# Performance work log

Hardware: AMD Instinct MI355X
Metric: run time of the kernel (lower is better)

Reference implementation:

```python
"""Hybrid decoder block: DSA-style indexer-selected sparse attention and RWKV-7 time mixing run
in parallel on one shared pre-RMSNorm input. Both branches come from a single combined input
projection, are merged by per-channel sigmoid gates (Griffin style) and then pass through one
output projection. A pre-RMSNorm SwiGLU channel mixer follows.

Inputs: x (BATCH, SEQ, D_MODEL) float32; per-layer parameters stacked on a leading DEPTH axis;
rel_bias (REL_BUCKETS, ATTN_HEADS) is one T5 relative-position table shared by all layers.
Output: (BATCH, SEQ, D_MODEL).
"""
import math
import jax, jax.numpy as jnp
from jax import lax
import numpy as np

D_MODEL = 1024
BATCH = 8
SEQ = 4096
DEPTH = 1

ATTN_HEADS = 8
ATTN_HEAD_DIM = 64
ATTN_WIDTH = ATTN_HEADS * ATTN_HEAD_DIM
IDX_HEADS = 8
IDX_DIM = 64
TOPK_MAX = 256
Q_BLOCK = 128
REL_BUCKETS = 32
REL_MAX_DISTANCE = 128
RWKV_HEADS = 8
RWKV_HEAD_DIM = 64
RWKV_WIDTH = RWKV_HEADS * RWKV_HEAD_DIM
DECAY_LORA = 64
AAA_LORA = 64
GATE_LORA = 160
FFN_HIDDEN = ((8 * D_MODEL + 3 * 256 - 1) // (3 * 256)) * 256

RMS_EPS = 1e-6
GN_EPS = 64e-5

ATTN_SPLITS = (ATTN_WIDTH, ATTN_WIDTH, ATTN_WIDTH, IDX_HEADS * IDX_DIM, IDX_DIM, IDX_HEADS)
RWKV_SPLITS = (RWKV_WIDTH, RWKV_WIDTH, RWKV_WIDTH, DECAY_LORA, AAA_LORA, GATE_LORA)
ATTN_IN = sum(ATTN_SPLITS)
RWKV_IN = sum(RWKV_SPLITS)
GATE_IN = 2 * D_MODEL
IN_WIDTH = ATTN_IN + RWKV_IN + GATE_IN


def _split(z, sizes):
    return jnp.split(z, [int(o) for o in np.cumsum(sizes)[:-1]], axis=-1)


def _rms_norm(x, gain):
    xf = x.astype(jnp.float32)
    y = xf * lax.rsqrt(jnp.mean(xf * xf, axis=-1, keepdims=True) + RMS_EPS)
    return (y * gain.astype(jnp.float32)).astype(x.dtype)


def _t5_bucket(dist):
    max_exact = REL_BUCKETS // 2
    d = jnp.maximum(dist, 0)
    log_ratio = jnp.log(jnp.maximum(d, 1).astype(jnp.float32) / max_exact) / math.log(REL_MAX_DISTANCE / max_exact)
    large = jnp.minimum(max_exact + (log_ratio * (REL_BUCKETS - max_exact)).astype(jnp.int32), REL_BUCKETS - 1)
    return jnp.where(d < max_exact, d, large)


def _sparse_attention(q, k, v, q_idx, k_idx, w_idx, rel_bias, topk):
    B, S, H, Dh = q.shape
    f32 = jnp.float32
    n_blocks = S // Q_BLOCK
    key_pos = jnp.arange(S, dtype=jnp.int32)
    batch_ix = jnp.arange(B)[:, None, None]
    k_idx32 = k_idx.astype(f32)
    rel_bias32 = rel_bias.astype(f32)
    scale = Dh ** -0.5

    def block(i):
        start = i * Q_BLOCK
        qb = lax.dynamic_slice_in_dim(q, start, Q_BLOCK, axis=1)
        qib = lax.dynamic_slice_in_dim(q_idx, start, Q_BLOCK, axis=1).astype(f32)
        wib = lax.dynamic_slice_in_dim(w_idx, start, Q_BLOCK, axis=1).astype(f32)
        q_pos = start + jnp.arange(Q_BLOCK, dtype=jnp.int32)
        head_scores = jax.nn.relu(jnp.einsum('bqhd,bsd->bqhs', qib, k_idx32) * IDX_DIM ** -0.5)
        scores = jnp.einsum('bqhs,bqh->bqs', head_scores, wib) * IDX_HEADS ** -0.5
        causal = key_pos[None, :] <= q_pos[:, None]
        scores = jnp.where(causal[None], scores, -jnp.inf)
        _, sel = lax.top_k(scores, topk)
        valid = sel <= q_pos[None, :, None]
        k_sel = k[batch_ix, sel]
        v_sel = v[batch_ix, sel]
        logits = jnp.einsum('bqhd,bqkhd->bhqk', qb, k_sel).astype(f32) * scale
        bias = rel_bias32[_t5_bucket(q_pos[None, :, None] - sel)]
        logits = logits + jnp.transpose(bias, (0, 3, 1, 2))
        logits = jnp.where(valid[:, None], logits, -jnp.inf)
        probs = jax.nn.softmax(logits, axis=-1).astype(v.dtype)
        return jnp.einsum('bhqk,bqkhd->bqhd', probs, v_sel)

    out = lax.map(block, jnp.arange(n_blocks, dtype=jnp.int32))
    return jnp.moveaxis(out, 0, 1).reshape(B, S, H * Dh)


def _rwkv7_time_mix(z, mu, w0, w2, a0, a2, g2, k_k, k_a, r_k, ln_w, ln_b):
    B, S, _ = z.shape
    H, N = RWKV_HEADS, RWKV_HEAD_DIM
    f32 = jnp.float32
    z = z.astype(f32)
    z_prev = jnp.pad(z, ((0, 0), (1, 0), (0, 0)))[:, :-1]
    z = z + mu * (z_prev - z)
    r, k, v, w_lo, a_lo, g_lo = _split(z, RWKV_SPLITS)
    w = -jax.nn.softplus(-(w0 + jnp.tanh(w_lo) @ w2)) - 0.5
    a = jax.nn.sigmoid(a0 + a_lo @ a2)
    g = jax.nn.sigmoid(g_lo) @ g2
    kk = (k * k_k).reshape(B, S, H, N)
    kk = kk / jnp.maximum(jnp.sqrt(jnp.sum(kk * kk, axis=-1, keepdims=True)), 1e-12)
    k = k * (1.0 + (a - 1.0) * k_a)

    def heads(t):
        return t.reshape(B, S, H, N)

    r_h, k_h, v_h, a_h = heads(r), heads(k), heads(v), heads(a)
    decay = jnp.exp(-jnp.exp(heads(w)))
    b_h = kk * a_h

    def step(state, inp):
        r_t, d_t, k_t, v_t, kk_t, b_t = inp
        s_a = jnp.einsum('bhvk,bhk->bhv', state, -kk_t)
        state = state * d_t[:, :, None, :] + s_a[..., None] * b_t[:, :, None, :] + v_t[..., None] * k_t[:, :, None, :]
        return state, jnp.einsum('bhvk,bhk->bhv', state, r_t)

    xs = tuple(jnp.moveaxis(t, 1, 0) for t in (r_h, decay, k_h, v_h, kk, b_h))
    _, y = lax.scan(step, jnp.zeros((B, H, N, N), f32), xs)
    y = jnp.moveaxis(y, 0, 1)
    mean = jnp.mean(y, axis=-1, keepdims=True)
    var = jnp.mean(jnp.square(y - mean), axis=-1, keepdims=True)
    y = ((y - mean) * lax.rsqrt(var + GN_EPS)).reshape(B, S, RWKV_WIDTH) * ln_w + ln_b
    bonus = jnp.sum(r_h * k_h * r_k, axis=-1, keepdims=True) * v_h
    y = y + bonus.reshape(B, S, RWKV_WIDTH)
    return y * g


def setup_inputs(seed: int = 0) -> dict:
    key = jax.random.key(seed)
    ks = jax.random.split(key, 24)
    L = DEPTH

    def nrm(k, shape, scale):
        return jax.random.normal(k, shape, jnp.float32) * scale

    return {
        'x': nrm(ks[0], (BATCH, SEQ, D_MODEL), 1.0),
        'mix_norm': 1.0 + nrm(ks[1], (L, D_MODEL), 0.02),
        'w_in': nrm(ks[2], (L, D_MODEL, IN_WIDTH), D_MODEL ** -0.5),
        'attn_q_norm': 1.0 + nrm(ks[3], (L, ATTN_HEAD_DIM), 0.02),
        'attn_k_norm': 1.0 + nrm(ks[4], (L, ATTN_HEAD_DIM), 0.02),
        'rel_bias': nrm(ks[5], (REL_BUCKETS, ATTN_HEADS), 0.5),
        'rwkv_mu': jax.random.uniform(ks[6], (L, RWKV_IN), jnp.float32, 0.0, 1.0),
        'rwkv_w0': nrm(ks[7], (L, RWKV_WIDTH), 0.5),
        'rwkv_w2': nrm(ks[8], (L, DECAY_LORA, RWKV_WIDTH), 0.1),
        'rwkv_a0': nrm(ks[9], (L, RWKV_WIDTH), 0.1),
        'rwkv_a2': nrm(ks[10], (L, AAA_LORA, RWKV_WIDTH), 0.1),
        'rwkv_g2': nrm(ks[11], (L, GATE_LORA, RWKV_WIDTH), GATE_LORA ** -0.5),
        'rwkv_k_k': 0.85 + nrm(ks[12], (L, RWKV_WIDTH), 0.02),
        'rwkv_k_a': 1.0 + nrm(ks[13], (L, RWKV_WIDTH), 0.02),
        'rwkv_r_k': nrm(ks[14], (L, RWKV_HEADS, RWKV_HEAD_DIM), 0.1),
        'rwkv_ln_w': 1.0 + nrm(ks[15], (L, RWKV_WIDTH), 0.02),
        'rwkv_ln_b': nrm(ks[16], (L, RWKV_WIDTH), 0.02),
        'w_branch_attn': nrm(ks[17], (L, ATTN_WIDTH, D_MODEL), ATTN_WIDTH ** -0.5),
        'w_branch_rwkv': nrm(ks[18], (L, RWKV_WIDTH, D_MODEL), RWKV_WIDTH ** -0.5),
        'w_out': nrm(ks[19], (L, D_MODEL, D_MODEL), D_MODEL ** -0.5),
        'ffn_norm': 1.0 + nrm(ks[20], (L, D_MODEL), 0.02),
        'w_gate_up': nrm(ks[21], (L, D_MODEL, 2 * FFN_HIDDEN), D_MODEL ** -0.5),
        'w_down': nrm(ks[22], (L, FFN_HIDDEN, D_MODEL), FFN_HIDDEN ** -0.5),
    }


def reference(x, mix_norm, w_in, attn_q_norm, attn_k_norm, rel_bias, rwkv_mu, rwkv_w0, rwkv_w2,
              rwkv_a0, rwkv_a2, rwkv_g2, rwkv_k_k, rwkv_k_a, rwkv_r_k, rwkv_ln_w, rwkv_ln_b,
              w_branch_attn, w_branch_rwkv, w_out, ffn_norm, w_gate_up, w_down):
    B, S, _ = x.shape
    topk = min(TOPK_MAX, S // 4)
    h = x
    for l in range(DEPTH):
        xn = _rms_norm(h, mix_norm[l])
        proj = xn @ w_in[l]
        attn_cols, rwkv_cols, gate_cols = _split(proj, (ATTN_IN, RWKV_IN, GATE_IN))
        q, k, v, q_idx, k_idx, w_idx = _split(attn_cols, ATTN_SPLITS)
        q = _rms_norm(q.reshape(B, S, ATTN_HEADS, ATTN_HEAD_DIM), attn_q_norm[l])
        k = _rms_norm(k.reshape(B, S, ATTN_HEADS, ATTN_HEAD_DIM), attn_k_norm[l])
        v = v.reshape(B, S, ATTN_HEADS, ATTN_HEAD_DIM)
        y_attn = _sparse_attention(q, k, v, q_idx.reshape(B, S, IDX_HEADS, IDX_DIM), k_idx, w_idx,
                                   rel_bias, topk)
        y_rwkv = _rwkv7_time_mix(rwkv_cols, rwkv_mu[l], rwkv_w0[l], rwkv_w2[l], rwkv_a0[l], rwkv_a2[l],
                                 rwkv_g2[l], rwkv_k_k[l], rwkv_k_a[l], rwkv_r_k[l], rwkv_ln_w[l],
                                 rwkv_ln_b[l]).astype(x.dtype)
        gate_attn, gate_rwkv = _split(gate_cols, (D_MODEL, D_MODEL))
        merged = (jax.nn.sigmoid(gate_attn) * (y_attn @ w_branch_attn[l])
                  + jax.nn.sigmoid(gate_rwkv) * (y_rwkv @ w_branch_rwkv[l]))
        h = h + merged @ w_out[l]
        hn = _rms_norm(h, ffn_norm[l])
        gate, up = _split(hn @ w_gate_up[l], (FFN_HIDDEN, FFN_HIDDEN))
        h = h + (jax.nn.silu(gate) * up) @ w_down[l]
    return h
```

## Files before the change

kernel.hip:

```cpp
#include <hip/hip_runtime.h>
#include <cstdio>
#include <cstdint>
namespace pg8 {
#define PG8_LAS __attribute__((address_space(3)))
typedef unsigned short bf16_t;
typedef short bf16x8 __attribute__((ext_vector_type(8)));
typedef float f32x4 __attribute__((ext_vector_type(4)));
typedef unsigned u32x4 __attribute__((ext_vector_type(4)));
constexpr int BM = 256, BK = 64, HALF = 128, HTB = HALF * BK * 2  , STAGE_BYTES = 8 * HTB, NXCD = 8, WGM = 8;

__host__ __device__ __forceinline__ int lds_byte(int r, int c) { const int st = (r >> 4) * 2 + (c >> 5), rr = r & 15, cc = c & 31, ob = rr * 64 + cc * 2; return st * 1024 + (ob ^ (((ob >> 9) & 1) << 5)); }
__host__ __device__ __forceinline__ void stage_rc(int b, int& R, int& C) { const int st = b / 1024, sb = b % 1024, swz = sb ^ (((sb >> 9) & 1) << 5); R = (st >> 1) * 16 + swz / 64; C = (st & 1) * 32 + (swz % 64) / 2; }
__host__ __device__ __forceinline__ int perm32(int rho) { const int n = rho >> 4, i = rho & 15; return 8 * (i >> 2) + 4 * n + (i & 3); }

struct Unit { int pm, pn; };
struct Gemm { const bf16_t* A; const bf16_t* Bt; int M, N, K; };

struct StaticOrder {
    int nM, nN, nwg, G, c;
    __host__ __device__ void init(int M, int N, int G_, int c_) { nM = M / BM; nN = N / BM; nwg = nM * nN; G = G_; c = c_; }
    __host__ __device__ bool next(int i, Unit& u) const {
        const long L = (long)i * G + c; if (L >= nwg) return false;
        int wgid = (int)L; { const int q = nwg / NXCD, r = nwg % NXCD, xcd = wgid % NXCD, off = wgid / NXCD; wgid = (xcd < r ? xcd * (q + 1) : r * (q + 1) + (xcd - r) * q) + off; }
        const int nig = WGM * nN, gid = wgid / nig, fm = gid * WGM, gsz = (nM - fm) < WGM ? (nM - fm) : WGM;
        u.pm = fm + ((wgid % nig) % gsz); u.pn = (wgid % nig) / gsz; return true;
    }
    __device__ __forceinline__ void a_ready(const Unit&) const {}
    __device__ __forceinline__ void done(const Unit&) const {}
};
__device__ __forceinline__ unsigned cvt_pk_bf16(float lo, float hi) { unsigned r; asm volatile("v_cvt_pk_bf16_f32 %0, %1, %2" : "=v"(r) : "v"(lo), "v"(hi)); return r; }
typedef float f32x2 __attribute__((ext_vector_type(2)));
template <class Epi, class Sched, bool ALIGN_EPI = false, bool SP2 = false>
__device__ __forceinline__ void gemm_phase(PG8_LAS unsigned char* lds, const Gemm g, const Sched& S, const Epi& E) {
    const int tid = threadIdx.x, wid = __builtin_amdgcn_readfirstlane(tid >> 6), lane = tid & 63, wr = wid >> 2, wc = wid & 3, fr = lane & 15, fq = lane >> 4;
    const int K = g.K, nt = K / BK;
    unsigned voffA[2], voffB[2];
#pragma unroll
    for (int i = 0; i < 2; ++i) { int R, C; stage_rc(tid * 16 + i * 8192, R, C); const int Rb = Epi::PERM ? ((R & ~31) + perm32(R & 31)) : R;
        voffA[i] = (unsigned)(R * K + C) * 2u; voffB[i] = (unsigned)(Rb * K + C) * 2u; }
    const size_t kstep = (size_t)(BK * 2);
    const size_t hstep = (size_t)HALF * K * 2;
    const size_t tstep = 2 * hstep;
    const unsigned ldsw = (unsigned)wid * 1024u;
    const int aoff = lds_byte(wr * 64 + fr, fq * 8), boff = lds_byte(wc * 32 + fr, fq * 8);
#define PG8_SA(b, h) (((b) * 2 + (h)) * HTB)
#define PG8_SB(b, h) ((4 + (b) * 2 + (h)) * HTB)
#define PG8_STAGE(bufoff, gbase, voff) do { _Pragma("unroll") for (int _i = 0; _i < 2; ++_i) \
        __builtin_amdgcn_global_load_lds((const unsigned*)((const char*)(gbase) + (voff)[_i]), (PG8_LAS unsigned*)(lds + (bufoff) + ldsw + _i * 8192), 16, 0, 0); } while (0)
#define PG8_LDA(dst, b, h) do { _Pragma("unroll") for (int m = 0; m < 4; ++m) _Pragma("unroll") for (int k = 0; k < 2; ++k) dst[m][k] = *(const PG8_LAS bf16x8*)(lds + PG8_SA(b, h) + aoff + m * 2048 + k * 1024); } while (0)
#define PG8_LDB(dst, b, h) do { _Pragma("unroll") for (int n = 0; n < 2; ++n) _Pragma("unroll") for (int k = 0; k < 2; ++k) dst[n][k] = *(const PG8_LAS bf16x8*)(lds + PG8_SB(b, h) + boff + n * 2048 + k * 1024); } while (0)
#define PG8_MMA(ai, bj, At, Bt) do { __builtin_amdgcn_s_setprio(1); _Pragma("unroll") for (int m = 0; m < 4; ++m) _Pragma("unroll") for (int n = 0; n < 2; ++n) _Pragma("unroll") for (int k = 0; k < 2; ++k) \
        acc[ai][bj][m][n] = __builtin_amdgcn_mfma_f32_16x16x32_bf16(Bt[n][k], At[m][k], acc[ai][bj][m][n], 0, 0, 0); __builtin_amdgcn_s_setprio(0); } while (0)
#define PG8_WAIT_V(n) asm volatile("s_waitcnt vmcnt(" #n ")" ::: "memory")
#define PG8_WAIT_L(n) asm volatile("s_waitcnt lgkmcnt(" #n ")" ::: "memory")
#define PG8_BAR __builtin_amdgcn_s_barrier()
#define PG8_SCHED __builtin_amdgcn_sched_barrier(0)
    Unit cur, nxt; int ui = 0;
    if (!S.next(0, cur)) return;
    f32x4 acc[2][2][4][2];
#pragma unroll
    for (int a = 0; a < 2; ++a)
#pragma unroll
        for (int b = 0; b < 2; ++b)
#pragma unroll
            for (int m = 0; m < 4; ++m)
#pragma unroll
                for (int n = 0; n < 2; ++n) acc[a][b][m][n] = (f32x4){0.f, 0.f, 0.f, 0.f};
    bf16x8 At[4][2], B0[2][2], B1[2][2];
    const char* cA = (const char*)g.A + (size_t)cur.pm * tstep; const char* cB = (const char*)g.Bt + (size_t)cur.pn * tstep;
    S.a_ready(cur);
    if constexpr (SP2) {
        PG8_STAGE(PG8_SB(0, 0), cB, voffB); PG8_STAGE(PG8_SB(0, 1), cB + hstep, voffB); PG8_STAGE(PG8_SA(0, 0), cA, voffA); PG8_STAGE(PG8_SA(0, 1), cA + hstep, voffA);
        if (wr == 1) PG8_BAR;
        PG8_WAIT_V(2); PG8_BAR;
        PG8_STAGE(PG8_SB(1, 0), cB + kstep, voffB); PG8_STAGE(PG8_SA(1, 0), cA + kstep, voffA); PG8_STAGE(PG8_SB(1, 1), cB + hstep + kstep, voffB);
        PG8_WAIT_V(6); PG8_BAR;
    } else {
        PG8_STAGE(PG8_SB(0, 0), cB, voffB); PG8_STAGE(PG8_SA(0, 0), cA, voffA); PG8_STAGE(PG8_SB(0, 1), cB + hstep, voffB); PG8_STAGE(PG8_SA(0, 1), cA + hstep, voffA);
        if (wr == 1) PG8_BAR;
        PG8_WAIT_V(4); PG8_BAR;
        PG8_STAGE(PG8_SB(1, 0), cB + kstep, voffB); PG8_STAGE(PG8_SA(1, 0), cA + kstep, voffA); PG8_STAGE(PG8_SB(1, 1), cB + hstep + kstep, voffB);
        PG8_WAIT_V(6); PG8_BAR;
    }
    for (;;) {
        const bool has_next = S.next(ui + 1, nxt);
        const char* nA = has_next ? (const char*)g.A + (size_t)nxt.pm * tstep : cA; const char* nB = has_next ? (const char*)g.Bt + (size_t)nxt.pn * tstep : cB;
        _Pragma("unroll 1") for (int t = 0; t < nt; t += 2) {
            if constexpr (Epi::MID_T > 0) { if (t == Epi::MID_T) E.mid(acc, cur, wr, wc, fr, fq); }
            const bool last = (t == nt - 2);
            const char* a1 = cA + (size_t)(t + 1) * kstep;
            const char* a2 = last ? nA : cA + (size_t)(t + 2) * kstep; const char* b2 = last ? nB : cB + (size_t)(t + 2) * kstep;
            const char* a3 = a2 + kstep; const char* b3 = b2 + kstep;
            if (last && has_next) S.a_ready(nxt);
            if constexpr (SP2) {
            PG8_LDB(B0, 0, 0); PG8_LDB(B1, 0, 1); PG8_SCHED; PG8_LDA(At, 0, 0); PG8_STAGE(PG8_SA(1, 1), a1 + hstep, voffA);
            PG8_WAIT_V(8); PG8_WAIT_L(0); PG8_BAR; PG8_MMA(0, 0, At, B0); PG8_MMA(0, 1, At, B1); PG8_BAR; PG8_SCHED;
            PG8_LDA(At, 0, 1); PG8_STAGE(PG8_SB(0, 0), b2, voffB); PG8_STAGE(PG8_SB(0, 1), b2 + hstep, voffB); PG8_STAGE(PG8_SA(0, 0), a2, voffA);
            PG8_WAIT_V(8); PG8_WAIT_L(0); PG8_BAR; PG8_MMA(1, 0, At, B0); PG8_MMA(1, 1, At, B1); PG8_BAR; PG8_SCHED;
            PG8_LDB(B0, 1, 0); PG8_LDB(B1, 1, 1); PG8_SCHED; PG8_LDA(At, 1, 0); PG8_STAGE(PG8_SA(0, 1), a2 + hstep, voffA);
            PG8_WAIT_V(8); PG8_WAIT_L(0); PG8_BAR; PG8_MMA(0, 0, At, B0); PG8_MMA(0, 1, At, B1); PG8_BAR; PG8_SCHED;
            PG8_LDA(At, 1, 1); PG8_STAGE(PG8_SB(1, 0), b3, voffB); PG8_STAGE(PG8_SB(1, 1), b3 + hstep, voffB); PG8_STAGE(PG8_SA(1, 0), a3, voffA);
            PG8_WAIT_V(8); PG8_WAIT_L(0); PG8_BAR; PG8_MMA(1, 0, At, B0); PG8_MMA(1, 1, At, B1); PG8_BAR; PG8_SCHED;
            } else {
            PG8_LDB(B0, 0, 0); PG8_SCHED; PG8_LDA(At, 0, 0); PG8_STAGE(PG8_SA(1, 1), a1 + hstep, voffA);
            PG8_WAIT_L(8); PG8_BAR; PG8_WAIT_L(0); PG8_MMA(0, 0, At, B0); PG8_BAR; PG8_SCHED;
            PG8_LDB(B1, 0, 1); PG8_STAGE(PG8_SB(0, 0), b2, voffB);
            PG8_BAR; PG8_WAIT_L(0); PG8_MMA(0, 1, At, B1); PG8_BAR;
            PG8_LDA(At, 0, 1); PG8_STAGE(PG8_SA(0, 0), a2, voffA);
            PG8_BAR; PG8_WAIT_L(0); PG8_MMA(1, 0, At, B0); PG8_BAR; PG8_SCHED;
            PG8_STAGE(PG8_SB(0, 1), b2 + hstep, voffB);
            PG8_WAIT_V(6); PG8_BAR; PG8_MMA(1, 1, At, B1); PG8_BAR;
            PG8_LDB(B0, 1, 0); PG8_SCHED; PG8_LDA(At, 1, 0); PG8_STAGE(PG8_SA(0, 1), a2 + hstep, voffA);
            PG8_WAIT_L(8); PG8_BAR; PG8_WAIT_L(0); PG8_MMA(0, 0, At, B0); PG8_BAR; PG8_SCHED;
            PG8_LDB(B1, 1, 1); PG8_STAGE(PG8_SB(1, 0), b3, voffB);
            PG8_BAR; PG8_WAIT_L(0); PG8_MMA(0, 1, At, B1); PG8_BAR;
            PG8_LDA(At, 1, 1); PG8_STAGE(PG8_SA(1, 0), a3, voffA);
            PG8_BAR; PG8_WAIT_L(0); PG8_MMA(1, 0, At, B0); PG8_BAR; PG8_SCHED;
            PG8_STAGE(PG8_SB(1, 1), b3 + hstep, voffB);
            PG8_WAIT_V(6); PG8_BAR; PG8_MMA(1, 1, At, B1); PG8_BAR;
            }
        }
        if constexpr (ALIGN_EPI) { if (wr == 0) PG8_BAR; }
        if constexpr (!Epi::AFTER_DRAIN) { E(acc, cur, wr, wc, fr, fq); S.done(cur); }
        if (!has_next) break;
#pragma unroll
        for (int a = 0; a < 2; ++a)
#pragma unroll
            for (int b = 0; b < 2; ++b)
#pragma unroll
                for (int m = 0; m < 4; ++m)
#pragma unroll
                    for (int n = 0; n < 2; ++n) acc[a][b][m][n] = (f32x4){0.f, 0.f, 0.f, 0.f};
        cur = nxt; cA = nA; cB = nB; ++ui;
        if constexpr (ALIGN_EPI) { if (wr == 1) PG8_BAR; }
    }
    PG8_WAIT_V(0);
    if constexpr (!ALIGN_EPI) { if (wr == 0) PG8_BAR; }
    PG8_BAR;
    if constexpr (Epi::AFTER_DRAIN) { E.fused(acc, cur, wr, wc, fr, fq, lds, wid, lane); S.done(cur); }
#undef PG8_SA
#undef PG8_SB
#undef PG8_STAGE
#undef PG8_LDA
#undef PG8_LDB
#undef PG8_MMA
#undef PG8_WAIT_V
#undef PG8_WAIT_L
#undef PG8_BAR
#undef PG8_SCHED
}
}
#define LAS __attribute__((address_space(3)))
typedef unsigned short bf16;
typedef short bf16x8 __attribute__((ext_vector_type(8)));
typedef float f32x4 __attribute__((ext_vector_type(4)));
typedef float f32x16 __attribute__((ext_vector_type(16)));
typedef unsigned u32x4 __attribute__((ext_vector_type(4)));
typedef unsigned u32x2 __attribute__((ext_vector_type(2)));
typedef short s16x4 __attribute__((ext_vector_type(4)));

constexpr int NB = 8, SEQ = 4096, T = NB * SEQ, DM = 1024;
constexpr int IN_W = 5992, NPROJ = 6144, RWW = 1824, FFH = 2816, LK = 384, LN_ = 1536;
constexpr float C2 = 0.125f * 1.4426950408889634f;
constexpr float LOG2E = 1.4426950408889634f;
constexpr size_t MiB = 1u << 20;
constexpr size_t WS_CTL = 0;
constexpr size_t WS_WIN = 1 * MiB, WS_WGU = 13 * MiB, WS_WD = 24 * MiB, WS_WO = 30 * MiB, WS_WBA = 32 * MiB, WS_WBR = 33 * MiB, WS_WL = 34 * MiB;
constexpr size_t WS_Q = 36 * MiB, WS_K = 68 * MiB, WS_V = 100 * MiB;
constexpr size_t WS_QI = 132 * MiB;
constexpr size_t WS_AA = 132 * MiB;
constexpr size_t WS_YA2 = 379 * MiB;
constexpr size_t WS_KI = 164 * MiB, WS_WI = 168 * MiB;
constexpr size_t WS_XN = 169 * MiB;
constexpr size_t WS_Z = 233 * MiB;
constexpr size_t WS_GG = 347 * MiB, WS_BV = 132 * MiB  , WS_KK = 265 * MiB, WS_BB = 297 * MiB;
constexpr size_t WS_MRG = 36 * MiB;
constexpr size_t WS_SSQ = 329 * MiB;
constexpr size_t WS_ACT = 331 * MiB;
constexpr size_t WS_SCR = 347 * MiB;
constexpr size_t WS_RKV = 347 * MiB;
constexpr size_t WS_A12 = 443 * MiB;
constexpr size_t WS_Y = 443 * MiB;
constexpr size_t WS_MASK = 475 * MiB;
constexpr size_t WS_RW = 36 * MiB, WS_Y0 = 68 * MiB, WS_P = 100 * MiB;
constexpr size_t WS_QT = 475 * MiB;
constexpr size_t WS_SC = 169 * MiB;
constexpr size_t WS_END = 507 * MiB;

constexpr int LDS_BYTES = 155648;

__device__ __forceinline__ unsigned f2bf(float f) { const __bf16 b = (__bf16)f; return (unsigned)__builtin_bit_cast(unsigned short, b); }
typedef float pk_f32x2_t __attribute__((ext_vector_type(2))); typedef __bf16 pk_bf16x2_t __attribute__((ext_vector_type(2)));
__device__ __forceinline__ unsigned pk2(float lo, float hi) { pk_f32x2_t v = {lo, hi}; pk_bf16x2_t b = __builtin_convertvector(v, pk_bf16x2_t); return __builtin_bit_cast(unsigned, b); }
__device__ __forceinline__ float bflo(unsigned w) { return __builtin_bit_cast(float, w << 16); }
__device__ __forceinline__ float bfhi(unsigned w) { return __builtin_bit_cast(float, w & 0xffff0000u); }
__device__ __forceinline__ float sigmoidf_(float x) { return __builtin_amdgcn_rcpf(1.0f + __expf(-x)); }
__device__ __forceinline__ void unpack8(const u32x4 w, float (&f)[8]) { f[0] = bflo(w.x); f[1] = bfhi(w.x); f[2] = bflo(w.y); f[3] = bfhi(w.y); f[4] = bflo(w.z); f[5] = bfhi(w.z); f[6] = bflo(w.w); f[7] = bfhi(w.w); }
__device__ __forceinline__ u32x4 pack8(const float (&f)[8]) { u32x4 w; w.x = pk2(f[0], f[1]); w.y = pk2(f[2], f[3]); w.z = pk2(f[4], f[5]); w.w = pk2(f[6], f[7]); return w; }

struct Args { const float* in[23]; float* out; unsigned char* ws; int ph_lo, ph_hi; };

struct Frame {
    LAS unsigned char* lds; int tid, lane, wave, vcu, G;
    const float* in[23]; float* out; unsigned char* ws;
};
#define EPI_ARGS const pg8::f32x4 (&acc)[2][2][4][2], const pg8::Unit& u, int wr, int wc, int fr, int fq
__device__ __forceinline__ void acc8(const pg8::f32x4 (&acc)[2][2][4][2], int ai, int bj, int m, float (&v)[8]) {
    const pg8::f32x4 a = acc[ai][bj][m][0], b = acc[ai][bj][m][1];
    v[0] = a[0]; v[1] = a[1]; v[2] = a[2]; v[3] = a[3]; v[4] = b[0]; v[5] = b[1]; v[6] = b[2]; v[7] = b[3];
}
__device__ __forceinline__ void ld8f(const float* p, float (&v)[8]) { const f32x4 a = *(const f32x4*)p, b = *(const f32x4*)(p + 4); v[0] = a[0]; v[1] = a[1]; v[2] = a[2]; v[3] = a[3]; v[4] = b[0]; v[5] = b[1]; v[6] = b[2]; v[7] = b[3]; }
__device__ __forceinline__ void st8f(float* p, const float (&v)[8]) { *(f32x4*)p = (f32x4){v[0], v[1], v[2], v[3]}; *(f32x4*)(p + 4) = (f32x4){v[4], v[5], v[6], v[7]}; }

struct EpiInProj {
    static constexpr bool PERM = true, AFTER_DRAIN = false; static constexpr int MID_T = 0;
    bf16 *Q, *K, *V, *QI, *KI, *Z, *G; float* WI; const float *qg, *kg;
    __device__ __forceinline__ void operator()(EPI_ARGS) const {
        const int pn = u.pn, row0 = u.pm * 256 + wr * 64 + fr;
        if (pn < 4) {
            const bool isq = pn < 2; const int head = 4 * (pn & 1) + wc;
            const float* gp = isq ? qg : kg; bf16* dst = isq ? Q : K; const float osc = isq ? C2 : 1.0f;
            float g0[8], g1[8]; ld8f(gp + 8 * fq, g0); ld8f(gp + 32 + 8 * fq, g1);
#pragma unroll
            for (int ai = 0; ai < 2; ++ai)
#pragma unroll
                for (int m = 0; m < 4; ++m) {
                    float a0[8], a1[8]; acc8(acc, ai, 0, m, a0); acc8(acc, ai, 1, m, a1);
                    float ss = 0.f;
#pragma unroll
                    for (int i = 0; i < 8; ++i) ss += a0[i] * a0[i] + a1[i] * a1[i];
                    ss += __shfl_xor(ss, 16); ss += __shfl_xor(ss, 32);
                    const float rs = rsqrtf(ss * (1.0f / 64.0f) + 1e-6f) * osc;
#pragma unroll
                    for (int i = 0; i < 8; ++i) { a0[i] *= rs * g0[i]; a1[i] *= rs * g1[i]; }
                    bf16* rp = dst + (size_t)(row0 + ai * 128 + m * 16) * 512 + head * 64 + 8 * fq;
                    *(u32x4*)rp = pack8(a0); *(u32x4*)(rp + 32) = pack8(a1);
                }
        } else if (pn < 8) {
            bf16* dst = pn < 6 ? V : QI; const int c0 = (pn & 1) * 256 + wc * 32 + 8 * fq;
#pragma unroll
            for (int ai = 0; ai < 2; ++ai)
#pragma unroll
                for (int m = 0; m < 4; ++m)
#pragma unroll
                    for (int bj = 0; bj < 2; ++bj) { float a[8]; acc8(acc, ai, bj, m, a); *(u32x4*)(dst + (size_t)(row0 + ai * 128 + m * 16) * 512 + c0 + bj * 128) = pack8(a); }
        } else if (pn < 16) {
#pragma unroll
            for (int bj = 0; bj < 2; ++bj) {
                const int cr = (pn - 8) * 256 + bj * 128 + wc * 32 + 8 * fq;
#pragma unroll
                for (int ai = 0; ai < 2; ++ai)
#pragma unroll
                    for (int m = 0; m < 4; ++m) {
                        float a[8]; acc8(acc, ai, bj, m, a); const size_t row = (size_t)(row0 + ai * 128 + m * 16);
                        if (cr < RWW) *(u32x4*)(Z + row * RWW + cr) = pack8(a);
                        else if (cr < RWW + 64) *(u32x4*)(KI + row * 64 + (cr - RWW)) = pack8(a);
                        else if (cr == RWW + 64) st8f(WI + row * 8, a);
                    }
            }
        } else {
            const int c0 = (pn - 16) * 128 + wc * 32 + 8 * fq;
#pragma unroll
            for (int ai = 0; ai < 2; ++ai)
#pragma unroll
                for (int m = 0; m < 4; ++m) { float ga[8], gr[8]; acc8(acc, ai, 0, m, ga); acc8(acc, ai, 1, m, gr);
#pragma unroll
                    for (int i = 0; i < 8; ++i) { const float sr_ = sigmoidf_(gr[i]); ga[i] = sigmoidf_(ga[i]) * __builtin_amdgcn_rcpf(sr_); gr[i] = sr_; }
                    bf16* gp = G + (size_t)(row0 + ai * 128 + m * 16) * 2048 + c0;
                    *(u32x4*)gp = pack8(ga); *(u32x4*)(gp + 1024) = pack8(gr); }
        }
    }
};
template <int MODE> struct EpiLora {
    static constexpr bool PERM = true, AFTER_DRAIN = false; static constexpr int MID_T = 0;
    float* DEC; bf16* O; const float* bias;
    __device__ __forceinline__ void operator()(EPI_ARGS) const {
        const int row0 = u.pm * 256 + wr * 64 + fr, c0 = u.pn * 256 + wc * 32 + 8 * fq;
#pragma unroll
        for (int bj = 0; bj < 2; ++bj) { const int c = c0 + bj * 128; float bv[8];
            if (MODE < 2) ld8f(bias + c, bv);
#pragma unroll
            for (int ai = 0; ai < 2; ++ai)
#pragma unroll
                for (int m = 0; m < 4; ++m) { float a[8]; acc8(acc, ai, bj, m, a); const size_t row = (size_t)(row0 + ai * 128 + m * 16);
                    if (MODE == 0) {
#pragma unroll
                        for (int i = 0; i < 8; ++i) a[i] = -0.6065306597126334f * sigmoidf_(a[i] + bv[i]);
                        st8f(DEC + row * 512 + c, a);
                    } else if (MODE == 1) {
#pragma unroll
                        for (int i = 0; i < 8; ++i) a[i] = sigmoidf_(a[i] + bv[i]);
                        *(u32x4*)(O + row * 512 + c) = pack8(a);
                    } else *(u32x4*)(O + row * 512 + c) = pack8(a);
                } }
    }
};
struct EpiLoraAll {
    static constexpr bool PERM = true, AFTER_DRAIN = false; static constexpr int MID_T = 0;
    float* DEC; bf16* AAo; bf16* GGo; const float* bias0; const float* bias1;
    __device__ __forceinline__ void operator()(EPI_ARGS) const {
        pg8::Unit v = u; v.pn = u.pn & 1; const int mode = u.pn >> 1;
        if (mode == 0) { EpiLora<0> E{DEC, nullptr, bias0}; E(acc, v, wr, wc, fr, fq); }
        else if (mode == 1) { EpiLora<1> E{nullptr, AAo, bias1}; E(acc, v, wr, wc, fr, fq); }
        else { EpiLora<2> E{nullptr, GGo, nullptr}; E(acc, v, wr, wc, fr, fq); }
    }
};
struct EpiBranchFused {
    static constexpr bool PERM = true, AFTER_DRAIN = false; static constexpr int MID_T = 8;
    const bf16* G; bf16* MRG;
    __device__ __forceinline__ void mid(pg8::f32x4 (&acc)[2][2][4][2], const pg8::Unit& u, int wr, int wc, int fr, int fq) const {
        const bf16* gb = G + (size_t)(u.pm * 256 + wr * 64 + fr) * 2048 + u.pn * 256 + wc * 32 + 8 * fq;
        asm volatile("" : "+v"(gb));
#pragma unroll
        for (int ai = 0; ai < 2; ++ai)
#pragma unroll
            for (int m = 0; m < 4; ++m) { const bf16* gp = gb + (size_t)(ai * 128 + m * 16) * 2048;
#pragma unroll
                for (int bj = 0; bj < 2; ++bj) { float g[8]; unpack8(*(const u32x4*)(gp + bj * 128), g);
                    acc[ai][bj][m][0] = acc[ai][bj][m][0] * (pg8::f32x4){g[0], g[1], g[2], g[3]}; acc[ai][bj][m][1] = acc[ai][bj][m][1] * (pg8::f32x4){g[4], g[5], g[6], g[7]}; }
                asm volatile("" ::: "memory"); }
    }
    __device__ __forceinline__ void operator()(EPI_ARGS) const {
        const int row0 = u.pm * 256 + wr * 64 + fr, c0 = u.pn * 256 + wc * 32 + 8 * fq;
#pragma unroll
        for (int ai = 0; ai < 2; ++ai)
#pragma unroll
            for (int m = 0; m < 4; ++m)
#pragma unroll
                for (int bj = 0; bj < 2; ++bj) {
                    float a[8], g[8]; acc8(acc, ai, bj, m, a); const size_t row = (size_t)(row0 + ai * 128 + m * 16); const int c = c0 + bj * 128;
                    unpack8(*(const u32x4*)(G + row * 2048 + 1024 + c), g);
#pragma unroll
                    for (int i = 0; i < 8; ++i) a[i] = g[i] * a[i];
                    *(u32x4*)(MRG + row * 1024 + c) = pack8(a);
                }
    }
};
struct EpiOut {
    static constexpr bool PERM = true, AFTER_DRAIN = false; static constexpr int MID_T = 0;
    const float* x; float* out; bf16* H1B; float* SSQ;
    __device__ __forceinline__ void operator()(EPI_ARGS) const {
        const int row0 = u.pm * 256 + wr * 64 + fr, c0 = u.pn * 256 + wc * 32 + 8 * fq;
#pragma unroll
        for (int ai = 0; ai < 2; ++ai)
#pragma unroll
            for (int m = 0; m < 4; ++m) {
                const size_t row = (size_t)(row0 + ai * 128 + m * 16); float ss = 0.f;
#pragma unroll
                for (int bj = 0; bj < 2; ++bj) {
                    float a[8], xv[8]; acc8(acc, ai, bj, m, a); const int c = c0 + bj * 128; ld8f(x + row * 1024 + c, xv);
#pragma unroll
                    for (int i = 0; i < 8; ++i) { a[i] += xv[i]; ss += a[i] * a[i]; }
                    *(u32x4*)(H1B + row * 1024 + c) = pack8(a);
                }
                ss += __shfl_xor(ss, 16); ss += __shfl_xor(ss, 32);
                if (fq == 0) SSQ[row * 16 + u.pn * 4 + wc] = ss;
            }
    }
};
struct EpiGateUp {
    static constexpr bool PERM = true, AFTER_DRAIN = false; static constexpr int MID_T = 0;
    const float* SSQ; bf16* ACT;
    __device__ __forceinline__ void operator()(EPI_ARGS) const {
        const int row0 = u.pm * 256 + wr * 64 + fr, c0 = u.pn * 128 + wc * 32 + 8 * fq;
#pragma unroll
        for (int ai = 0; ai < 2; ++ai)
#pragma unroll
            for (int m = 0; m < 4; ++m) {
                const size_t row = (size_t)(row0 + ai * 128 + m * 16);
                const f32x4 s0 = *(const f32x4*)(SSQ + row * 16), s1 = *(const f32x4*)(SSQ + row * 16 + 4), s2 = *(const f32x4*)(SSQ + row * 16 + 8), s3 = *(const f32x4*)(SSQ + row * 16 + 12);
                const float tot = ((s0[0] + s0[1]) + (s0[2] + s0[3])) + ((s1[0] + s1[1]) + (s1[2] + s1[3])) + ((s2[0] + s2[1]) + (s2[2] + s2[3])) + ((s3[0] + s3[1]) + (s3[2] + s3[3]));
                const float rs = rsqrtf(tot * (1.0f / 1024.0f) + 1e-6f);
                float gt[8], up[8]; acc8(acc, ai, 0, m, gt); acc8(acc, ai, 1, m, up);
#pragma unroll
                for (int i = 0; i < 8; ++i) { const float gv = gt[i] * rs; gt[i] = gv * sigmoidf_(gv) * (up[i] * rs); }
                *(u32x4*)(ACT + row * FFH + c0) = pack8(gt);
            }
    }
};
struct EpiDown {
    static constexpr bool PERM = true, AFTER_DRAIN = false; static constexpr int MID_T = 0;
    float* out; const bf16* H1B;
    __device__ __forceinline__ void operator()(EPI_ARGS) const {
        const int row0 = u.pm * 256 + wr * 64 + fr, c0 = u.pn * 256 + wc * 32 + 8 * fq;
#pragma unroll
        for (int ai = 0; ai < 2; ++ai)
#pragma unroll
            for (int m = 0; m < 4; ++m)
#pragma unroll
                for (int bj = 0; bj < 2; ++bj) {
                    float a[8], h[8]; acc8(acc, ai, bj, m, a); const size_t off = (size_t)(row0 + ai * 128 + m * 16) * 1024 + c0 + bj * 128; unpack8(*(const u32x4*)(H1B + off), h);
#pragma unroll
                    for (int i = 0; i < 8; ++i) a[i] += h[i];
                    st8f(out + off, a);
                }
    }
};
struct WRow { const float* W; int ld, sc, koff, kcnt; };
__device__ __forceinline__ WRow wrow(const Frame& F, int mat, int n) {
    WRow r; r.koff = 0;
    switch (mat) {
    case 0: { r.W = F.in[2]; r.ld = IN_W; r.kcnt = 1024; const int pn = n >> 8, c = n & 255;
        if (pn < 4) { const int head = 4 * (pn & 1) + ((c >> 5) & 3), dim = ((c >> 7) << 5) + (c & 31); r.sc = (pn >> 1) * 512 + head * 64 + dim; }
        else if (pn < 8) r.sc = n;
        else if (pn < 16) { const int cr = n - 2048; r.sc = cr < RWW ? 2120 + cr : (cr < RWW + 64 ? 2048 + (cr - RWW) : (cr < RWW + 72 ? 2112 + (cr - RWW - 64) : -1)); }
        else { const int c = n & 255; r.sc = 3944 + (c < 128 ? 0 : 1024) + 128 * (pn - 16) + (c & 127); }
        break; }
    case 1: r.W = F.in[17]; r.ld = 1024; r.kcnt = 512; r.sc = n; break;
    case 3: r.W = F.in[19]; r.ld = 1024; r.kcnt = 1024; r.sc = n; break;
    case 4: { r.W = F.in[21]; r.ld = 2 * FFH; r.kcnt = 1024; const int pn = n >> 8, c = n & 255; r.sc = c < 128 ? 128 * pn + c : FFH + 128 * pn + (c - 128); break; }
    case 5: r.W = F.in[22]; r.ld = 1024; r.kcnt = FFH; r.sc = n; break;
    default: { r.ld = 512; if (n < 512) { r.W = F.in[8]; r.sc = n; r.koff = 0; r.kcnt = 64; } else if (n < 1024) { r.W = F.in[10]; r.sc = n - 512; r.koff = 64; r.kcnt = 64; } else { r.W = F.in[11]; r.sc = n - 1024; r.koff = 128; r.kcnt = 160; } break; }
    }
    return r;
}
struct P0Dec { int mat, Kout, nblk, r; bf16* WT; const float* scale; };
__device__ __forceinline__ P0Dec p0_dec(const Frame& F, int it) {
    constexpr int I0 = 16 * (NPROJ / 32), I1 = 16 * 32, I3 = 16 * 32, I4 = 16 * (2 * FFH / 32), I5 = (FFH / 64) * 32;
    unsigned char* ws = F.ws; P0Dec d; d.scale = nullptr; int r = it;
    if (r < I0) { d.mat = 0; d.Kout = 1024; d.nblk = NPROJ / 32; d.WT = (bf16*)(ws + WS_WIN); d.r = r; return d; } r -= I0;
    if (r < I1) { d.mat = 1; d.Kout = 1024; d.nblk = 32; d.WT = (bf16*)(ws + WS_WBA); d.r = r; return d; } r -= I1;
    if (r < I3) { d.mat = 3; d.Kout = 1024; d.nblk = 32; d.WT = (bf16*)(ws + WS_WO); d.r = r; return d; } r -= I3;
    if (r < I4) { d.mat = 4; d.Kout = 1024; d.nblk = 2 * FFH / 32; d.WT = (bf16*)(ws + WS_WGU); d.scale = F.in[20]; d.r = r; return d; } r -= I4;
    if (r < I5) { d.mat = 5; d.Kout = FFH; d.nblk = 32; d.WT = (bf16*)(ws + WS_WD); d.r = r; return d; } r -= I5;
    d.mat = 6; d.Kout = LK; d.nblk = LN_ / 32; d.WT = (bf16*)(ws + WS_WL); d.r = r; return d;
}
__device__ __forceinline__ void p0_load(const Frame& F, const P0Dec& d, float (&v)[32], f32x4 (&sv)[2]) {
    const int lane = F.lane, kb = d.r / d.nblk, nb = d.r % d.nblk, k0 = 64 * kb, n0 = 32 * nb;
    WRow r = wrow(F, d.mat, n0 + (lane & 31));
    if (d.mat == 1 && k0 >= 512) { r.W = F.in[18]; r.koff = 512; }
#pragma unroll
    for (int i = 0; i < 32; ++i) { const int kk = 2 * i + (lane >> 5), ks = k0 + kk - r.koff; v[i] = 0.f;
        if (r.sc >= 0 && ks >= 0 && ks < r.kcnt) v[i] = r.W[(size_t)ks * r.ld + r.sc]; }
    sv[0] = (f32x4){1.f, 1.f, 1.f, 1.f}; sv[1] = sv[0];
    if (d.scale) { const f32x4* sp = (const f32x4*)(d.scale + k0 + 8 * (lane & 7)); sv[0] = sp[0]; sv[1] = sp[1]; }
}
__device__ __forceinline__ void p0_store(const Frame& F, const P0Dec& d, const float (&v)[32], const f32x4 (&sv)[2], LAS float* scr) {
    const int lane = F.lane, kb = d.r / d.nblk, nb = d.r % d.nblk, k0 = 64 * kb, n0 = 32 * nb;
#pragma unroll
    for (int i = 0; i < 32; ++i) scr[(2 * i + (lane >> 5)) * 33 + (lane & 31)] = v[i];
    asm volatile("s_waitcnt lgkmcnt(0)" ::: "memory");
    const int c = lane & 7;
#pragma unroll
    for (int j = 0; j < 4; ++j) { const int n = (lane >> 3) + 8 * j; const LAS float* s = scr + (8 * c) * 33 + n;
        u32x4 o; o.x = pk2(s[0 * 33] * sv[0][0], s[1 * 33] * sv[0][1]); o.y = pk2(s[2 * 33] * sv[0][2], s[3 * 33] * sv[0][3]);
        o.z = pk2(s[4 * 33] * sv[1][0], s[5 * 33] * sv[1][1]); o.w = pk2(s[6 * 33] * sv[1][2], s[7 * 33] * sv[1][3]);
        *(u32x4*)(d.WT + (size_t)(n0 + n) * d.Kout + k0 + 8 * c) = o; }
    asm volatile("s_waitcnt lgkmcnt(0)" ::: "memory");
}
__device__ __forceinline__ float wave_sum(float v) {
#pragma unroll
    for (int o = 1; o < 64; o <<= 1) v += __shfl_xor(v, o);
    return v;
}
__device__ __forceinline__ void phase_p0(const Frame& F) {
    LAS float* scr = (LAS float*)(F.lds + F.wave * 16384);
    const int gw = F.vcu * 8 + F.wave, NGW = F.G * 8;
    constexpr int I0 = 16 * (NPROJ / 32), I1 = 16 * 32, I2 = 0, I3 = 16 * 32, I4 = 16 * (2 * FFH / 32), I5 = (FFH / 64) * 32, I6 = (LK / 64) * (LN_ / 32);
    constexpr int NITEMS = I0 + I1 + I2 + I3 + I4 + I5 + I6;
    unsigned char* ws = F.ws;
    {
        float va[32], vb[32]; f32x4 sa[2], sb[2]; P0Dec da, db;
        if (gw < NITEMS) { da = p0_dec(F, gw); p0_load(F, da, va, sa); }
#pragma unroll 1
        for (int it = gw; it < NITEMS; it += NGW) {
            const bool hb = it + NGW < NITEMS;
            if (hb) { db = p0_dec(F, it + NGW); p0_load(F, db, vb, sb); }
            p0_store(F, da, va, sa, scr);
            if (hb) { da = db; sa[0] = sb[0]; sa[1] = sb[1];
#pragma unroll
                for (int i = 0; i < 32; ++i) va[i] = vb[i]; }
        }
    }
    const float* gain = F.in[1]; bf16* XN = (bf16*)(ws + WS_XN);
    f32x4 gv[4];
#pragma unroll
    for (int j = 0; j < 4; ++j) gv[j] = *((const f32x4*)gain + F.lane + 64 * j);
    f32x4 v[4][4], vn[4][4];
#define P0_XLOAD(dst, mm) _Pragma("unroll") for (int q = 0; q < 4; ++q) { const f32x4* xr = (const f32x4*)(F.in[0] + (size_t)((mm) + q) * DM) + F.lane; \
            _Pragma("unroll") for (int j = 0; j < 4; ++j) dst[q][j] = xr[64 * j]; }
    if (4 * gw < T) P0_XLOAD(v, 4 * gw);
#pragma unroll 1
    for (int m0 = 4 * gw; m0 < T; m0 += 4 * NGW) {
        const bool hn = m0 + 4 * NGW < T;
        if (hn) P0_XLOAD(vn, m0 + 4 * NGW);
        float s[4];
#pragma unroll
        for (int q = 0; q < 4; ++q) { s[q] = 0.f;
#pragma unroll
            for (int j = 0; j < 4; ++j) s[q] += (v[q][j][0] * v[q][j][0] + v[q][j][1] * v[q][j][1]) + (v[q][j][2] * v[q][j][2] + v[q][j][3] * v[q][j][3]); }
#pragma unroll
        for (int o = 1; o < 64; o <<= 1) {
#pragma unroll
            for (int q = 0; q < 4; ++q) s[q] += __shfl_xor(s[q], o); }
#pragma unroll
        for (int q = 0; q < 4; ++q) { const float rs = rsqrtf(s[q] * (1.0f / DM) + 1e-6f); u32x2* o = (u32x2*)(XN + (size_t)(m0 + q) * DM) + F.lane;
#pragma unroll
            for (int j = 0; j < 4; ++j) { u32x2 w; w.x = pk2(v[q][j][0] * rs * gv[j][0], v[q][j][1] * rs * gv[j][1]); w.y = pk2(v[q][j][2] * rs * gv[j][2], v[q][j][3] * rs * gv[j][3]); o[64 * j] = w; } }
        if (hn) {
#pragma unroll
            for (int q = 0; q < 4; ++q) {
#pragma unroll
                for (int j = 0; j < 4; ++j) v[q][j] = vn[q][j]; } }
    }
#undef P0_XLOAD
}
__device__ __forceinline__ void phase_pr1(const Frame& F) {
    const bf16* Z = (const bf16*)(F.ws + WS_Z); bf16* A12 = (bf16*)(F.ws + WS_A12); const float* mu = F.in[6];
    if (F.tid >= 480) return;
    const int rsub = F.tid / 48, c = 192 + F.tid % 48;
    if (c >= 228) {
        for (int m0 = 4 * (10 * F.vcu + rsub); m0 < T; m0 += 40 * F.G) {
#pragma unroll
            for (int q = 0; q < 4; ++q) *(u32x4*)(A12 + (size_t)(m0 + q) * LK + 288 + 8 * (c - 228)) = (u32x4){0u, 0u, 0u, 0u}; }
        return;
    }
    float muv[8]; ld8f(mu + 8 * c, muv);
    const int col = 8 * c;
    for (int m0 = 4 * (10 * F.vcu + rsub); m0 < T; m0 += 40 * F.G) {
        u32x4 raw[5]; raw[0] = (u32x4){0u, 0u, 0u, 0u}; if ((m0 & (SEQ - 1)) != 0) raw[0] = *(const u32x4*)(Z + (size_t)(m0 - 1) * RWW + col);
#pragma unroll
        for (int q = 0; q < 4; ++q) raw[q + 1] = *(const u32x4*)(Z + (size_t)(m0 + q) * RWW + col);
        float zp[8]; unpack8(raw[0], zp);
#pragma unroll
        for (int q = 0; q < 4; ++q) {
            const int m = m0 + q; float zc[8], z[8]; unpack8(raw[q + 1], zc);
#pragma unroll
            for (int i = 0; i < 8; ++i) { z[i] = zc[i] + muv[i] * (zp[i] - zc[i]); zp[i] = zc[i]; }
            if (col < 1600) {
#pragma unroll
                for (int i = 0; i < 8; ++i) z[i] = 1.0f - 2.0f * __builtin_amdgcn_rcpf(1.0f + __expf(2.0f * z[i]));
                *(u32x4*)(A12 + (size_t)m * LK + (col - 1536)) = pack8(z);
            } else if (col < 1664) *(u32x4*)(A12 + (size_t)m * LK + 64 + (col - 1600)) = pack8(z);
            else {
#pragma unroll
                for (int i = 0; i < 8; ++i) z[i] = sigmoidf_(z[i]);
                *(u32x4*)(A12 + (size_t)m * LK + 128 + (col - 1664)) = pack8(z);
            }
        }
    }
}
__device__ __forceinline__ float sum8(float v) { v += __shfl_xor(v, 1); v += __shfl_xor(v, 2); v += __shfl_xor(v, 4); return v; }
__device__ __forceinline__ void phase_pr2(const Frame& F) {
    bf16* RKV = (bf16*)(F.ws + WS_RKV); const bf16* AA = (const bf16*)(F.ws + WS_AA); bf16* KK = (bf16*)(F.ws + WS_KK); bf16* BB = (bf16*)(F.ws + WS_BB);
    const int gw = F.vcu * 8 + F.wave, NGW = F.G * 8, l = F.lane;
    float kkw[8], kaw[8]; ld8f(F.in[12] + 8 * l, kkw); ld8f(F.in[13] + 8 * l, kaw);
    for (int m = gw; m < T; m += NGW) {
        float k[8], a[8], kk[8], b[8]; unpack8(*(const u32x4*)(RKV + (size_t)m * 1536 + 512 + 8 * l), k); unpack8(*(const u32x4*)(AA + (size_t)m * 512 + 8 * l), a);
        float ss = 0.f;
#pragma unroll
        for (int i = 0; i < 8; ++i) { kk[i] = k[i] * kkw[i]; ss += kk[i] * kk[i]; }
        ss = sum8(ss);
        const float inv = 1.0f / fmaxf(sqrtf(ss), 1e-12f);
#pragma unroll
        for (int i = 0; i < 8; ++i) { kk[i] *= inv; b[i] = kk[i] * a[i]; k[i] = k[i] * (1.0f + (a[i] - 1.0f) * kaw[i]); }
        *(u32x4*)(KK + (size_t)m * 512 + 8 * l) = pack8(kk); *(u32x4*)(BB + (size_t)m * 512 + 8 * l) = pack8(b); *(u32x4*)(RKV + (size_t)m * 1536 + 512 + 8 * l) = pack8(k);
    }
}
__device__ __forceinline__ void phase_post(const Frame& F) {
    const bf16* Y = (const bf16*)(F.ws + WS_Y); const bf16* GG = (const bf16*)(F.ws + WS_GG); const bf16* BV = (const bf16*)(F.ws + WS_BV); bf16* YA2 = (bf16*)(F.ws + WS_YA2);
    const int gw = F.vcu * 8 + F.wave, NGW = F.G * 8, l = F.lane;
    float lw[8], lb[8]; ld8f(F.in[15] + 8 * l, lw); ld8f(F.in[16] + 8 * l, lb);
    for (int m0 = 2 * gw; m0 < T; m0 += 2 * NGW) {
        u32x4 ry[2], rb[2], rg[2];
#pragma unroll
        for (int q = 0; q < 2; ++q) { const size_t o = (size_t)(m0 + q) * 512 + 8 * l; ry[q] = *(const u32x4*)(Y + o); rb[q] = *(const u32x4*)(BV + o); rg[q] = *(const u32x4*)(GG + o); }
#pragma unroll
        for (int q = 0; q < 2; ++q) {
            float y[8], bv[8], g[8]; unpack8(ry[q], y); unpack8(rb[q], bv); unpack8(rg[q], g);
            float s = 0.f;
#pragma unroll
            for (int i = 0; i < 8; ++i) s += y[i];
            s = sum8(s);
            const float mean = s * (1.0f / 64.0f); float qq = 0.f;
#pragma unroll
            for (int i = 0; i < 8; ++i) { y[i] -= mean; qq += y[i] * y[i]; }
            qq = sum8(qq);
            const float rs = rsqrtf(qq * (1.0f / 64.0f) + 64e-5f);
#pragma unroll
            for (int i = 0; i < 8; ++i) y[i] = ((y[i] * rs) * lw[i] + lb[i] + bv[i]) * g[i];
            *(u32x4*)(YA2 + (size_t)(m0 + q) * 1024 + 512 + 8 * l) = pack8(y);
        }
    }
}
#define DPP_ADD(x, ctrl) x += __builtin_bit_cast(float, __builtin_amdgcn_update_dpp(0, __builtin_bit_cast(int, x), ctrl, 0xf, 0xf, true))
__device__ __forceinline__ float rowsum16(float x) { DPP_ADD(x, 0xB1); DPP_ADD(x, 0x4E); DPP_ADD(x, 0x141); DPP_ADD(x, 0x140); return x; }
namespace scn { constexpr int CH = 32, STEP_F = 5 * 64 + 16, BUF_F = CH * STEP_F; }
__device__ __forceinline__ void phase_scan(const Frame& F) {
    using namespace scn;
#define SC_BAR() asm volatile("s_waitcnt lgkmcnt(0)\n\ts_barrier" ::: "memory")
    typedef float f32x2 __attribute__((ext_vector_type(2)));
    const bf16* RKV = (const bf16*)(F.ws + WS_RKV); const bf16* KK = (const bf16*)(F.ws + WS_KK); const bf16* BB = (const bf16*)(F.ws + WS_BB);
    const float* DEC = (const float*)(F.ws + WS_XN); bf16* Y = (bf16*)(F.ws + WS_Y);
    const int bh = F.vcu >> 2, b = bh >> 3, h = bh & 7, vq0 = (F.vcu & 3) * 16;
    const size_t mb = (size_t)b * SEQ;
    LAS float* ring = (LAS float*)F.lds;
    constexpr int NCH = SEQ / CH;
    __syncthreads();
    if (F.wave >= 4) {
        const int lt = F.tid - 256, st = lt >> 3, e8 = lt & 7;
        const bf16* pR = RKV + (mb + st) * 1536 + h * 64 + 8 * e8; const bf16* pK = pR + 512;
        const bf16* pKK = KK + (mb + st) * 512 + h * 64 + 8 * e8; const bf16* pB = BB + (mb + st) * 512 + h * 64 + 8 * e8;
        const float* pD = DEC + (mb + st) * 512 + h * 64 + 8 * e8;
        const int vs = lt >> 3, ve = (lt & 7) * 2;
        const bf16* pV = RKV + (mb + vs) * 1536 + 1024 + h * 64 + vq0 + ve;
        u32x4 gk, gb, gc, gr; f32x4 gd0, gd1; unsigned gv;
#define SC_LOAD(c) do { const size_t o_ = (size_t)(c) * CH; gk = *(const u32x4*)(pKK + o_ * 512); gb = *(const u32x4*)(pB + o_ * 512); gc = *(const u32x4*)(pK + o_ * 1536); gr = *(const u32x4*)(pR + o_ * 1536); \
            gd0 = *(const f32x4*)(pD + o_ * 512); gd1 = *(const f32x4*)(pD + o_ * 512 + 4); gv = *(const unsigned*)(pV + o_ * 1536); } while (0)
#define SC_W8(dst, q_) do { *(LAS f32x4*)(dst) = (f32x4){bflo((q_)[0]), bfhi((q_)[0]), bflo((q_)[1]), bfhi((q_)[1])}; *(LAS f32x4*)((dst) + 4) = (f32x4){bflo((q_)[2]), bfhi((q_)[2]), bflo((q_)[3]), bfhi((q_)[3])}; } while (0)
#define SC_STORE(buf) do { LAS float* d_ = ring + (buf) * BUF_F + st * STEP_F + 8 * e8; SC_W8(d_, gk); SC_W8(d_ + 64, gb); SC_W8(d_ + 128, gc); SC_W8(d_ + 192, gr); \
            *(LAS f32x4*)(d_ + 256) = gd0; *(LAS f32x4*)(d_ + 260) = gd1; LAS float* v_ = ring + (buf) * BUF_F + vs * STEP_F + 320 + ve; v_[0] = bflo(gv); v_[1] = bfhi(gv); } while (0)
        SC_LOAD(0); SC_STORE(0); SC_LOAD(1);
        SC_BAR();
        for (int c = 0; c < NCH; ++c) {
            if (c + 1 < NCH) { SC_STORE((c + 1) & 1); if (c + 2 < NCH) SC_LOAD(c + 2); }
            SC_BAR();
        }
#undef SC_LOAD
#undef SC_W8
#undef SC_STORE
    } else {
        const int rr = F.lane >> 4, kp = F.lane & 15, vl = 4 * F.wave + rr;
        bf16* pY = Y + (mb + kp) * 512 + h * 64 + vq0 + vl;
        f32x2 S01 = {0.f, 0.f}, S23 = {0.f, 0.f};
        struct StepIn { f32x4 kk, bb, kc, rc, dc; float vv; };
#define SC_RD(dst, p_, vp_) do { (dst).kk = *(const LAS f32x4*)(p_); (dst).bb = *(const LAS f32x4*)((p_) + 64); (dst).kc = *(const LAS f32x4*)((p_) + 128); (dst).rc = *(const LAS f32x4*)((p_) + 192); \
            (dst).dc = *(const LAS f32x4*)((p_) + 256); (dst).vv = *(vp_); } while (0)
#define SC_UPD(in) do { const f32x2 sa2_ = {sa_cur, sa_cur}, vv2_ = {(in).vv, (in).vv}; \
            S01 = S01 * (f32x2){(in).dc[0], (in).dc[1]} + (sa2_ * (f32x2){(in).bb[0], (in).bb[1]} + vv2_ * (f32x2){(in).kc[0], (in).kc[1]}); \
            S23 = S23 * (f32x2){(in).dc[2], (in).dc[3]} + (sa2_ * (f32x2){(in).bb[2], (in).bb[3]} + vv2_ * (f32x2){(in).kc[2], (in).kc[3]}); } while (0)
#define SC_DUAL(in_c, in_n, sidx) do { \
            const f32x2 t1_ = S01 * (f32x2){(in_c).rc[0], (in_c).rc[1]} + S23 * (f32x2){(in_c).rc[2], (in_c).rc[3]}; \
            const f32x2 t0_ = S01 * (f32x2){(in_n).kk[0], (in_n).kk[1]} + S23 * (f32x2){(in_n).kk[2], (in_n).kk[3]}; \
            float y_ = t1_[0] + t1_[1], sa_ = t0_[0] + t0_[1]; \
            DPP_ADD(sa_, 0xB1); DPP_ADD(y_, 0xB1); DPP_ADD(sa_, 0x4E); DPP_ADD(y_, 0x4E); DPP_ADD(sa_, 0x141); DPP_ADD(y_, 0x141); DPP_ADD(sa_, 0x140); DPP_ADD(y_, 0x140); \
            sa_cur = -sa_; ykeep = (kp == ((sidx) & 15)) ? y_ : ykeep; } while (0)
#define SC_SOLO_SA(in_n) do { const f32x2 t0_ = S01 * (f32x2){(in_n).kk[0], (in_n).kk[1]} + S23 * (f32x2){(in_n).kk[2], (in_n).kk[3]}; float sa_ = t0_[0] + t0_[1]; sa_cur = -rowsum16(sa_); } while (0)
#define SC_SOLO_Y(in_c, sidx) do { const f32x2 t1_ = S01 * (f32x2){(in_c).rc[0], (in_c).rc[1]} + S23 * (f32x2){(in_c).rc[2], (in_c).rc[3]}; float y_ = t1_[0] + t1_[1]; y_ = rowsum16(y_); \
            ykeep = (kp == ((sidx) & 15)) ? y_ : ykeep; } while (0)
        SC_BAR();
        float ykeep = 0.f, sa_cur = 0.f;
        for (int c = 0; c < NCH; ++c) {
            const LAS float* base = ring + (c & 1) * BUF_F + 4 * kp;
            const LAS float* vbase = ring + (c & 1) * BUF_F + 320 + vl;
            StepIn A0, A1, A2, A3, B0, B1, B2, B3;
            SC_RD(A0, base, vbase); SC_RD(A1, base + STEP_F, vbase + STEP_F); SC_RD(A2, base + 2 * STEP_F, vbase + 2 * STEP_F); SC_RD(A3, base + 3 * STEP_F, vbase + 3 * STEP_F);
            SC_SOLO_SA(A0);
#pragma unroll 1
            for (int s = 0; s < CH; s += 8) {
                const LAS float* pb = base + (s + 4) * STEP_F; const LAS float* vb_ = vbase + (s + 4) * STEP_F;
                SC_RD(B0, pb, vb_); SC_RD(B1, pb + STEP_F, vb_ + STEP_F); SC_RD(B2, pb + 2 * STEP_F, vb_ + 2 * STEP_F); SC_RD(B3, pb + 3 * STEP_F, vb_ + 3 * STEP_F);
                SC_UPD(A0); SC_DUAL(A0, A1, s); SC_UPD(A1); SC_DUAL(A1, A2, s + 1); SC_UPD(A2); SC_DUAL(A2, A3, s + 2); SC_UPD(A3); SC_DUAL(A3, B0, s + 3);
                const bool more = (s + 8 < CH);
                if (more) { const LAS float* pa = base + (s + 8) * STEP_F; const LAS float* va_ = vbase + (s + 8) * STEP_F;
                    SC_RD(A0, pa, va_); SC_RD(A1, pa + STEP_F, va_ + STEP_F); SC_RD(A2, pa + 2 * STEP_F, va_ + 2 * STEP_F); SC_RD(A3, pa + 3 * STEP_F, va_ + 3 * STEP_F); }
                SC_UPD(B0); SC_DUAL(B0, B1, s + 4); SC_UPD(B1); SC_DUAL(B1, B2, s + 5); SC_UPD(B2); SC_DUAL(B2, B3, s + 6); SC_UPD(B3);
                if (more) SC_DUAL(B3, A0, s + 7); else SC_SOLO_Y(B3, s + 7);
                if ((s & 8) != 0) pY[(size_t)(c * CH + s - 8) * 512] = (bf16)f2bf(ykeep);
            }
            SC_BAR();
        }
#undef SC_RD
#undef SC_UPD
#undef SC_DUAL
#undef SC_SOLO_SA
#undef SC_SOLO_Y
    }
}
#define CNT4_GE(c_, cand_, a0_, a1_, a2_, a3_) do { unsigned long long m0_, m1_, m2_, m3_; \
        asm volatile("v_cmp_le_u32_e64 %1, %5, %6\n\tv_cmp_le_u32_e64 %2, %5, %7\n\tv_cmp_le_u32_e64 %3, %5, %8\n\tv_cmp_le_u32_e64 %4, %5, %9\n\t" \
                     "v_addc_co_u32_e64 %0, %1, 0, %0, %1\n\tv_addc_co_u32_e64 %0, %2, 0, %0, %2\n\tv_addc_co_u32_e64 %0, %3, 0, %0, %3\n\tv_addc_co_u32_e64 %0, %4, 0, %0, %4" \
                     : "+v"(c_), "=&s"(m0_), "=&s"(m1_), "=&s"(m2_), "=&s"(m3_) : "s"(cand_), "v"(a0_), "v"(a1_), "v"(a2_), "v"(a3_)); } while (0)
__device__ __forceinline__ int wave_isum(int v) {
#define DPP_IADD(x, ctrl) x += __builtin_amdgcn_update_dpp(0, x, ctrl, 0xf, 0xf, true)
    DPP_IADD(v, 0xB1); DPP_IADD(v, 0x4E); DPP_IADD(v, 0x141); DPP_IADD(v, 0x140);
#undef DPP_IADD
    return __builtin_amdgcn_readlane(v, 0) + __builtin_amdgcn_readlane(v, 16) + __builtin_amdgcn_readlane(v, 32) + __builtin_amdgcn_readlane(v, 48);
}
__device__ __forceinline__ unsigned bs_bfi(unsigned m, unsigned a, unsigned b) { return (m & a) | (~m & b); }
template <int OFF, int N> __device__ __forceinline__ void bs_transpose32(unsigned (&a)[N]) {
#define BS_STAGE(J, M) _Pragma("unroll") for (int k0 = 0; k0 < 32; k0 += 2 * (J)) { _Pragma("unroll") for (int k1 = 0; k1 < (J); ++k1) { const int k = OFF + k0 + k1; \
        const unsigned lo = a[k], hi = a[k + (J)]; a[k] = bs_bfi((M), lo, hi << (J)); a[k + (J)] = bs_bfi((M), lo >> (J), hi); } }
    BS_STAGE(16, 0x0000FFFFu) BS_STAGE(8, 0x00FF00FFu) BS_STAGE(4, 0x0F0F0F0Fu) BS_STAGE(2, 0x33333333u) BS_STAGE(1, 0x55555555u)
#undef BS_STAGE
}
template <int NR> __device__ __forceinline__ void bs_transpose_h(unsigned (&a)[NR]) {
#define BS_STAGE(J, M) _Pragma("unroll") for (int k0 = 0; k0 < NR; k0 += 2 * (J)) { _Pragma("unroll") for (int k1 = 0; k1 < (J); ++k1) { const int k = k0 + k1; \
        const unsigned lo = a[k], hi = a[k + (J)]; a[k] = bs_bfi((M), lo, hi << (J)); a[k + (J)] = bs_bfi((M), lo >> (J), hi); } }
    if (NR == 32) { BS_STAGE(16, 0x0000FFFFu) }
    BS_STAGE(8, 0x00FF00FFu) BS_STAGE(4, 0x0F0F0F0Fu) BS_STAGE(2, 0x33333333u) BS_STAGE(1, 0x55555555u)
#undef BS_STAGE
}
__device__ __forceinline__ unsigned bs_spread16(unsigned x) { x = (x | (x << 8)) & 0x00FF00FFu; x = (x | (x << 4)) & 0x0F0F0F0Fu; x = (x | (x << 2)) & 0x33333333u; x = (x | (x << 1)) & 0x55555555u; return x; }
__device__ __forceinline__ unsigned bs_inter16(unsigned e, unsigned o) { return bs_spread16(e & 0xFFFFu) | (bs_spread16(o & 0xFFFFu) << 1); }
template <int NW> __device__ __forceinline__ void idx_select_h(const Frame& F, const unsigned* rowu, const int p, const int jng, unsigned long long* mrow) {
    constexpr int K = 32 * NW, NR = K / 2;
    const int lane = F.lane, kb = K * lane;
    unsigned a[NR];
    if (kb <= p) {
#pragma unroll
        for (int q = 0; q < NR / 4; ++q) { const u32x4 v = *(const u32x4*)(rowu + NR * lane + 4 * q);
#pragma unroll
            for (int e = 0; e < 4; ++e) { const unsigned w = v[e]; const unsigned m = (w >> 15) & 0x00010001u; a[4 * q + e] = w ^ (((m << 15) - m) | 0x80008000u); } }
    } else {
#pragma unroll
        for (int i = 0; i < NR; ++i) a[i] = 0u; }
    int nv = p - kb + 1; nv = nv < 0 ? 0 : (nv > K ? K : nv);
    const int ne = (nv + 1) >> 1, no = nv >> 1;
    const unsigned VE = ne >= 32 ? 0xFFFFFFFFu : ((1u << ne) - 1u), VO = no >= 32 ? 0xFFFFFFFFu : ((1u << no) - 1u);
    unsigned A0, A1, S0 = 0u, S1 = 0u;
    if (NW == 2) { A0 = VE; A1 = VO; } else { A0 = VE | (VO << 16); A1 = 0u; }
    bool ties = false; int need = 0;
    if (p >= 256) {
        bs_transpose_h<NR>(a);
        int G = 0; bool exact = false;
#pragma unroll
        for (int b = 15; b >= 0; --b) {
            const unsigned o0 = A0 & a[b], o1 = (NW == 2) ? (A1 & a[(NW == 2 ? 16 : 0) + b]) : 0u;
            const int t = G + wave_isum(__builtin_popcount(o0) + __builtin_popcount(o1));
            if (t >= 256) { A0 = o0; A1 = o1; if (t == 256) { exact = true; break; } }
            else { G = t; S0 |= o0; S1 |= o1; A0 ^= o0; A1 ^= o1; }
        }
        need = 256 - G;
        if (!exact) { const int ce = wave_isum(__builtin_popcount(A0) + __builtin_popcount(A1)); ties = (ce != need); }
    }
    unsigned mS_lo, mS_hi, mA_lo, mA_hi;
    if (NW == 2) { mS_lo = bs_inter16(S0, S1); mS_hi = bs_inter16(S0 >> 16, S1 >> 16); mA_lo = bs_inter16(A0, A1); mA_hi = bs_inter16(A0 >> 16, A1 >> 16); }
    else { mS_lo = bs_inter16(S0, S0 >> 16); mS_hi = 0u; mA_lo = bs_inter16(A0, A0 >> 16); mA_hi = 0u; }
    if (!ties) { mS_lo |= mA_lo; mS_hi |= mA_hi; }
    else {
        const int cl = __builtin_popcount(mA_lo) + __builtin_popcount(mA_hi); int inc = cl;
#pragma unroll
        for (int o = 1; o < 64; o <<= 1) { const int y = __shfl_up(inc, o); if (lane >= o) inc += y; }
        int r = need - (inc - cl); r = r < 0 ? 0 : (r > cl ? cl : r);
        unsigned long long x = ((unsigned long long)mA_hi << 32) | (unsigned long long)mA_lo;
        while (r > 0) { const unsigned long long low = x & (~x + 1ull); mS_lo |= (unsigned)low; mS_hi |= (unsigned)(low >> 32); x ^= low; --r; }
    }
    if (NW == 2) { if (lane < jng) mrow[(size_t)lane * SEQ] = ((unsigned long long)mS_hi << 32) | (unsigned long long)mS_lo; }
    else { if (lane < 2 * jng) ((unsigned*)(mrow + (size_t)(lane >> 1) * SEQ))[lane & 1] = mS_lo; }
}
__device__ __forceinline__ float relu1(float x) { const int i = __builtin_bit_cast(int, x); return __builtin_bit_cast(float, i > 0 ? i : 0); }
__device__ __forceinline__ void phase_idx(const Frame& F) {
    const bf16* QI = (const bf16*)(F.ws + WS_QI); const bf16* KI = (const bf16*)(F.ws + WS_KI); const float* WI = (const float*)(F.ws + WS_WI);
    unsigned* SCRU = (unsigned*)(F.ws + WS_SCR) + (size_t)F.vcu * (32 * (SEQ / 2)); unsigned long long* MASK = (unsigned long long*)(F.ws + WS_MASK);
    const int lane = F.lane, wave = F.wave, r = lane & 31, hh = lane >> 5, g_ = r >> 2;
    const int qsel = 2 * (g_ & 1) + (g_ >> 2), hsel = 4 * ((g_ >> 1) & 1) + (r & 3);
    const int b = F.vcu >> 5, ii = F.vcu & 31;
    for (int gi = 0; gi < 4; ++gi) {
        const int g = gi == 0 ? ii : (gi == 1 ? 63 - ii : (gi == 2 ? 64 + ii : 127 - ii));
        const int p0 = 32 * g; const size_t mb = (size_t)b * SEQ; const size_t mq = mb + p0 + 4 * wave;
        bf16x8 a[4];
#pragma unroll
        for (int ks = 0; ks < 4; ++ks) a[ks] = *(const bf16x8*)(QI + (mq + qsel) * 512 + hsel * 64 + 16 * ks + 8 * hh);
        float wv[16];
#pragma unroll
        for (int qq = 0; qq < 2; ++qq) { const f32x4 w0 = *(const f32x4*)(WI + (mq + 2 * hh + qq) * 8), w1 = *(const f32x4*)(WI + (mq + 2 * hh + qq) * 8 + 4);
            wv[8 * qq + 0] = w0[0]; wv[8 * qq + 1] = w0[1]; wv[8 * qq + 2] = w0[2]; wv[8 * qq + 3] = w0[3]; wv[8 * qq + 4] = w1[0]; wv[8 * qq + 5] = w1[1]; wv[8 * qq + 6] = w1[2]; wv[8 * qq + 7] = w1[3]; }
        unsigned* srow = SCRU + (size_t)(4 * wave + 2 * hh) * (SEQ / 2);
        const int nkt = g + 1, nch = (nkt + 7) >> 3;
        const int skey = F.tid >> 3, sc = F.tid & 7;
        const bf16* ksrc = KI + (mb + skey) * 64 + 8 * sc;
        u32x4 st[4];
#define IDX_LOAD(ch) _Pragma("unroll") for (int i_ = 0; i_ < 4; ++i_) st[i_] = *(const u32x4*)(ksrc + (size_t)((ch) * 256 + 64 * i_) * 64)
#define IDX_STORE(buf) _Pragma("unroll") for (int i_ = 0; i_ < 4; ++i_) { const int row_ = 64 * i_ + 32 * (skey & 1) + (skey >> 1);     \
            *(LAS u32x4*)(F.lds + (buf) * 32768 + row_ * 128 + ((sc ^ ((row_ >> 1) & 7)) << 4)) = st[i_]; }
#define IDX_BAR() asm volatile("s_waitcnt lgkmcnt(0)\n\ts_barrier" ::: "memory")
        IDX_LOAD(0);
        IDX_BAR();
        IDX_STORE(0);
        if (nch > 1) IDX_LOAD(1);
        for (int ch = 0; ch < nch; ++ch) {
            IDX_BAR();
            const LAS unsigned char* cb = F.lds + (ch & 1) * 32768;
            bf16x8 bfA[2][4], bfB[2][4]; f32x16 accA[2], accB[2];
#define IDX_READ(bf_, tb_) _Pragma("unroll") for (int t2 = 0; t2 < 2; ++t2) { const int key = 32 * ((tb_) + t2) + r; const LAS unsigned char* kb = cb + key * 128; const int sw = (key >> 1) & 7; \
                _Pragma("unroll") for (int ks = 0; ks < 4; ++ks) bf_[t2][ks] = *(const LAS bf16x8*)(kb + (((2 * ks + hh) ^ sw) << 4)); }
#define IDX_MMA(acc_, bf_) { _Pragma("unroll") for (int t2 = 0; t2 < 2; ++t2) acc_[t2] = (f32x16){0.f, 0.f, 0.f, 0.f, 0.f, 0.f, 0.f, 0.f, 0.f, 0.f, 0.f, 0.f, 0.f, 0.f, 0.f, 0.f}; \
                _Pragma("unroll") for (int ks = 0; ks < 4; ++ks) { _Pragma("unroll") for (int t2 = 0; t2 < 2; ++t2) acc_[t2] = __builtin_amdgcn_mfma_f32_32x32x16_bf16(a[ks], bf_[t2][ks], acc_[t2], 0, 0, 0); } }
#define IDX_EPI(acc_, tb_) { float s_[2][2]; _Pragma("unroll") for (int t2 = 0; t2 < 2; ++t2) { float s0 = 0.f, s1 = 0.f; \
                _Pragma("unroll") for (int hd = 0; hd < 8; ++hd) { s0 += wv[hd] * relu1(acc_[t2][hd]); s1 += wv[8 + hd] * relu1(acc_[t2][8 + hd]); } s_[t2][0] = s0; s_[t2][1] = s1; } \
                const int ui = 128 * ch + 16 * (tb_) + r;                \
                srow[ui] = __builtin_bit_cast(unsigned, __builtin_amdgcn_cvt_pkrtz(s_[0][0], s_[1][0])); srow[SEQ / 2 + ui] = __builtin_bit_cast(unsigned, __builtin_amdgcn_cvt_pkrtz(s_[0][1], s_[1][1])); }
            IDX_READ(bfA, 0)
            IDX_MMA(accA, bfA) IDX_READ(bfB, 2)
            IDX_MMA(accB, bfB) IDX_READ(bfA, 4) IDX_EPI(accA, 0)
            IDX_MMA(accA, bfA) IDX_READ(bfB, 6) IDX_EPI(accB, 2)
            IDX_MMA(accB, bfB) IDX_EPI(accA, 4)
            IDX_EPI(accB, 6)
#undef IDX_READ
#undef IDX_MMA
#undef IDX_EPI
            if (ch + 1 < nch) { IDX_STORE((ch + 1) & 1); if (ch + 2 < nch) IDX_LOAD(ch + 2); }
        }
#undef IDX_LOAD
#undef IDX_STORE
#undef IDX_BAR
        asm volatile("s_waitcnt vmcnt(0)\n\tbuffer_inv sc1" ::: "memory");
        const int jng = ((p0 + 31) >> 6) + 1;
        if (jng <= 32) {
#pragma unroll 1
            for (int i = 0; i < 4; ++i) { const int p = p0 + 4 * wave + i; idx_select_h<1>(F, SCRU + (size_t)(4 * wave + i) * (SEQ / 2), p, jng, MASK + (size_t)(b * 64) * SEQ + p); }
        } else {
#pragma unroll 1
            for (int i = 0; i < 4; ++i) { const int p = p0 + 4 * wave + i; idx_select_h<2>(F, SCRU + (size_t)(4 * wave + i) * (SEQ / 2), p, jng, MASK + (size_t)(b * 64) * SEQ + p); }
        }
        asm volatile("s_waitcnt vmcnt(0)" ::: "memory");
    }
}
namespace att {
constexpr int L_K = 0, L_V = 16384, L_WS = 32768, L_OST = L_WS + 8 * 256, L_BT = L_OST + 8 * 4096, L_LUT = L_BT + 512, L_END = L_LUT + 256;
__device__ __forceinline__ int crow(int r, int hi) { return (r & 3) + 8 * (r >> 2) + 4 * hi; }
typedef float f32x2_t __attribute__((ext_vector_type(2))); typedef __bf16 bf16x2_t __attribute__((ext_vector_type(2)));
__device__ __forceinline__ unsigned cvtpk(float lo, float hi) { f32x2_t v = {lo, hi}; bf16x2_t b = __builtin_convertvector(v, bf16x2_t); return __builtin_bit_cast(unsigned, b); }
__device__ __forceinline__ int t5_bucket(int d) {
    if (d < 16) return d;
    return 16 + (d >= 19) + (d >= 21) + (d >= 24) + (d >= 27) + (d >= 31) + (d >= 35) + (d >= 40) + (d >= 46) + (d >= 52) + (d >= 59) + (d >= 67) + (d >= 77) + (d >= 87) + (d >= 99) + (d >= 113);
}
}
__device__ __forceinline__ void phase_attn(const Frame& F) {
    using namespace att;
    const bf16* Qg = (const bf16*)(F.ws + WS_Q); const bf16* Kg = (const bf16*)(F.ws + WS_K); const bf16* Vg = (const bf16*)(F.ws + WS_V); bf16* Og = (bf16*)(F.ws + WS_YA2);
    const unsigned long long* MASK = (const unsigned long long*)(F.ws + WS_MASK); const float* relb = F.in[5];
    const int tid = F.tid, lane = F.lane, wid = F.wave, r32 = lane & 31, hi = lane >> 5;
    const int bh = F.vcu >> 2, b = bh >> 3, h = bh & 7, sx = F.vcu & 3;
    LAS unsigned char* lds = F.lds;
    LAS float* btab = (LAS float*)(lds + L_BT);
    LAS float* wsf = (LAS float*)(lds + L_WS) + wid * 64;
#define ATT_BAR() asm volatile("s_waitcnt lgkmcnt(0)\n\ts_barrier" ::: "memory")
    __syncthreads();
    if (tid < 128) { const int bk = t5_bucket(tid); btab[tid] = (relb[bk * 8 + h] - relb[31 * 8 + h]) * LOG2E; }
    if (tid < 64) ((LAS float*)(lds + L_LUT))[tid] = (((tid >> 2) >> (tid & 3)) & 1) ? 0.f : -1.0e30f;
    const unsigned lutb = (unsigned)(uintptr_t)(lds + L_LUT);
    const size_t mb = (size_t)b * SEQ;
    const unsigned vb0 = (unsigned)(uintptr_t)(lds + L_V) + ((lane >> 4) & 1) * 32 + (lane & 3) * 8 + (4 * hi + ((lane & 15) >> 2)) * 64;
    for (int ui = 0; ui < 4; ++ui) {
        const int qb = ui == 0 ? sx : (ui == 1 ? 7 - sx : (ui == 2 ? 8 + sx : 15 - sx));
        const int q0 = 256 * qb, qw = q0 + 32 * wid;
        const bf16* Qw = Qg + (mb + qw) * 512 + h * 64;
        bf16x8 qr[4];
#pragma unroll
        for (int d0 = 0; d0 < 4; ++d0) qr[d0] = *(const bf16x8*)(Qw + (size_t)r32 * 512 + d0 * 16 + hi * 8);
        f32x16 o0 = {0.f, 0.f, 0.f, 0.f, 0.f, 0.f, 0.f, 0.f, 0.f, 0.f, 0.f, 0.f, 0.f, 0.f, 0.f, 0.f}, o1 = o0, osum = o0;
        const int NT = 4 * qb + 4, ktw = (qw + 31) >> 6;
        const bf16* ksrc = Kg + (mb + lane) * 512 + h * 64 + wid * 8;
        const bf16* vsrc = Vg + (mb + 16 * (wid & 3) + (lane >> 2)) * 512 + h * 64 + (wid >> 2) * 32 + (lane & 3) * 8;
        const unsigned long long* msrc = MASK + (size_t)(b * 64) * SEQ + qw + r32;
        u32x4 kreg = *(const u32x4*)ksrc, vreg = *(const u32x4*)vsrc;
        unsigned long long mw = msrc[0];
        ATT_BAR();
        *(LAS u32x4*)(lds + L_K + wid * 1024 + lane * 16) = kreg; *(LAS u32x4*)(lds + L_V + wid * 1024 + lane * 16) = vreg;
        kreg = *(const u32x4*)(ksrc + (size_t)64 * 512); vreg = *(const u32x4*)(vsrc + (size_t)64 * 512);
        for (int kt = 0; kt < NT; ++kt) {
            const int bo = (kt & 1) * 8192;
            ATT_BAR();
            unsigned long long mwn = 0ull;
            if (kt + 1 <= ktw) mwn = msrc[(size_t)(kt + 1) * SEQ];
            if (kt <= ktw) {
                f32x16 p0, p1;
                { const unsigned al = ((unsigned)mw >> (4 * hi) & 0x0F0F0F0Fu) << 4, ah = ((unsigned)(mw >> 32) >> (4 * hi) & 0x0F0F0F0Fu) << 4;
#pragma unroll
                  for (int g4 = 0; g4 < 4; ++g4) {
                      const f32x4 t0 = *(const LAS f32x4*)(uintptr_t)(lutb + ((al >> (8 * g4)) & 0xFFu)), t1 = *(const LAS f32x4*)(uintptr_t)(lutb + ((ah >> (8 * g4)) & 0xFFu));
                      p0[4 * g4] = t0[0]; p0[4 * g4 + 1] = t0[1]; p0[4 * g4 + 2] = t0[2]; p0[4 * g4 + 3] = t0[3];
                      p1[4 * g4] = t1[0]; p1[4 * g4 + 1] = t1[1]; p1[4 * g4 + 2] = t1[2]; p1[4 * g4 + 3] = t1[3]; } }
                const LAS unsigned char* kb = lds + L_K + bo + hi * 1024 + r32 * 16;
#pragma unroll
                for (int d0 = 0; d0 < 4; ++d0) { const bf16x8 b0 = *(const LAS bf16x8*)(kb + d0 * 2048), b1 = *(const LAS bf16x8*)(kb + d0 * 2048 + 512);
                    p0 = __builtin_amdgcn_mfma_f32_32x32x16_bf16(b0, qr[d0], p0, 0, 0, 0); p1 = __builtin_amdgcn_mfma_f32_32x32x16_bf16(b1, qr[d0], p1, 0, 0, 0); }
                if (64 * kt + 63 + 112 >= qw) {
                    const int dbase = qw + r32 - 64 * kt - 4 * hi;
#pragma unroll
                    for (int r = 0; r < 16; ++r) { const int c = (r & 3) + 8 * (r >> 2); int d0_ = dbase - c, d1_ = d0_ - 32;
                        d0_ = d0_ < 0 ? 0 : (d0_ > 127 ? 127 : d0_); d1_ = d1_ < 0 ? 0 : (d1_ > 127 ? 127 : d1_); p0[r] += btab[d0_]; p1[r] += btab[d1_]; }
                }
#pragma unroll
                for (int r = 0; r < 16; ++r) { p0[r] = __builtin_amdgcn_exp2f(p0[r]); p1[r] = __builtin_amdgcn_exp2f(p1[r]); }
                u32x4 pw0, pw1, pw2, pw3;
                pw0 = (u32x4){cvtpk(p0[0], p0[1]), cvtpk(p0[2], p0[3]), cvtpk(p0[4], p0[5]), cvtpk(p0[6], p0[7])};
                pw1 = (u32x4){cvtpk(p0[8], p0[9]), cvtpk(p0[10], p0[11]), cvtpk(p0[12], p0[13]), cvtpk(p0[14], p0[15])};
                pw2 = (u32x4){cvtpk(p1[0], p1[1]), cvtpk(p1[2], p1[3]), cvtpk(p1[4], p1[5]), cvtpk(p1[6], p1[7])};
                pw3 = (u32x4){cvtpk(p1[8], p1[9]), cvtpk(p1[10], p1[11]), cvtpk(p1[12], p1[13]), cvtpk(p1[14], p1[15])};
                const bf16x8 pa0 = __builtin_bit_cast(bf16x8, pw0), pa1 = __builtin_bit_cast(bf16x8, pw1), pa2 = __builtin_bit_cast(bf16x8, pw2), pa3 = __builtin_bit_cast(bf16x8, pw3);
                { const bf16x8 ones = {(short)0x3F80, (short)0x3F80, (short)0x3F80, (short)0x3F80, (short)0x3F80, (short)0x3F80, (short)0x3F80, (short)0x3F80};
                  osum = __builtin_amdgcn_mfma_f32_32x32x16_bf16(pa0, ones, osum, 0, 0, 0); osum = __builtin_amdgcn_mfma_f32_32x32x16_bf16(pa1, ones, osum, 0, 0, 0);
                  osum = __builtin_amdgcn_mfma_f32_32x32x16_bf16(pa2, ones, osum, 0, 0, 0); osum = __builtin_amdgcn_mfma_f32_32x32x16_bf16(pa3, ones, osum, 0, 0, 0); }
                const unsigned vb = vb0 + bo;
#pragma unroll
                for (int d0 = 0; d0 < 2; ++d0) { s16x4 lo[4], hv[4];
#pragma unroll
                    for (int ks = 0; ks < 4; ++ks) {
                        asm volatile("ds_read_b64_tr_b16 %0,%1 offset:%c2" : "=&v"(lo[ks]) : "v"(vb), "i"(d0 * 4096 + ks * 1024) : "memory");
                        asm volatile("ds_read_b64_tr_b16 %0,%1 offset:%c2" : "=&v"(hv[ks]) : "v"(vb), "i"(d0 * 4096 + ks * 1024 + 512) : "memory"); }
                    asm volatile("s_waitcnt lgkmcnt(0)" ::: "memory"); __builtin_amdgcn_sched_barrier(0);
#define PKV(k) (bf16x8){lo[k][0], lo[k][1], lo[k][2], lo[k][3], hv[k][0], hv[k][1], hv[k][2], hv[k][3]}
                    f32x16 oo = d0 == 0 ? o0 : o1;
                    oo = __builtin_amdgcn_mfma_f32_32x32x16_bf16(pa0, PKV(0), oo, 0, 0, 0); oo = __builtin_amdgcn_mfma_f32_32x32x16_bf16(pa1, PKV(1), oo, 0, 0, 0);
                    oo = __builtin_amdgcn_mfma_f32_32x32x16_bf16(pa2, PKV(2), oo, 0, 0, 0); oo = __builtin_amdgcn_mfma_f32_32x32x16_bf16(pa3, PKV(3), oo, 0, 0, 0);
                    if (d0 == 0) o0 = oo; else o1 = oo;
#undef PKV
                }
            }
            mw = mwn;
            if (kt + 1 < NT) {
                const int bn = ((kt + 1) & 1) * 8192;
                *(LAS u32x4*)(lds + L_K + bn + wid * 1024 + lane * 16) = kreg; *(LAS u32x4*)(lds + L_V + bn + wid * 1024 + lane * 16) = vreg;
                if (kt + 2 < NT) { kreg = *(const u32x4*)(ksrc + (size_t)(kt + 2) * 64 * 512); vreg = *(const u32x4*)(vsrc + (size_t)(kt + 2) * 64 * 512); }
            }
        }
        float rli[16];
#pragma unroll
        for (int r = 0; r < 16; ++r) rli[r] = __builtin_amdgcn_rcpf(osum[r]);
        bf16* Ow = Og + (mb + qw) * 1024 + h * 64;
        LAS bf16* stg = (LAS bf16*)(lds + L_OST) + wid * 2048;
#pragma unroll
        for (int r = 0; r < 16; ++r) { const int orow = crow(r, hi); stg[orow * 64 + r32] = (bf16)f2bf(o0[r] * rli[r]); stg[orow * 64 + 32 + r32] = (bf16)f2bf(o1[r] * rli[r]); }
        asm volatile("s_waitcnt lgkmcnt(0)" ::: "memory");
#pragma unroll
        for (int i = 0; i < 4; ++i) { const int row = i * 8 + (lane >> 3), ch = lane & 7; const u32x4 v = *(const LAS u32x4*)(stg + row * 64 + ch * 8); *(u32x4*)(Ow + (size_t)row * 1024 + ch * 8) = v; }
        asm volatile("s_waitcnt lgkmcnt(0)" ::: "memory");
    }
    __syncthreads();
#undef ATT_BAR
}
namespace rc {
constexpr int PB = 72;
constexpr int MB = 64 * PB * 2;
constexpr int O_KG = 0, O_RG = MB, O_BN = 2 * MB, O_KN = 3 * MB;
constexpr int O_BET = 4 * MB, O_KET = 5 * MB, O_VT = 6 * MB;
constexpr int O_AKK = 7 * MB, O_ARB = 8 * MB, O_ARK = 9 * MB;
constexpr int O_WT = 10 * MB, O_UT = 11 * MB;
constexpr int O_AKB = 12 * MB;
constexpr int PF2 = 65;
constexpr int O_F1 = 13 * MB;
constexpr int O_F2 = O_F1 + 64 * 16 * 4;
constexpr int O_G63 = O_F2 + 64 * PF2 * 4;
constexpr int O_TI = O_G63 + 512;
constexpr int O_RT = O_TI + 4 * 16 * 64;
constexpr int O_END = O_RT + 2 * 64 * 64;
static_assert(O_END <= LDS_BYTES - 512, "RC1 LDS map");
typedef float f32x4v __attribute__((ext_vector_type(4)));
__device__ __forceinline__ f32x4v mma(bf16x8 a, bf16x8 b, f32x4v c) { return __builtin_amdgcn_mfma_f32_16x16x32_bf16(a, b, c, 0, 0, 0); }
__device__ __forceinline__ f32x4v tile(const LAS unsigned char* A, const LAS unsigned char* Bt, int rt, int ct, int fr, int fq, f32x4v acc) {
    const LAS unsigned char* pa = A + ((16 * rt + fr) * PB + 8 * fq) * 2; const LAS unsigned char* pb = Bt + ((16 * ct + fr) * PB + 8 * fq) * 2;
    acc = mma(*(const LAS bf16x8*)pa, *(const LAS bf16x8*)pb, acc);
    acc = mma(*(const LAS bf16x8*)(pa + 64), *(const LAS bf16x8*)(pb + 64), acc);
    return acc;
}
template <bool SA, bool SB> __device__ __forceinline__ f32x4v tileS(const LAS unsigned char* A, const LAS unsigned char* Bt, int rt, int ct, int fr, int fq, f32x4v acc) {
    const int ra = 16 * rt + fr, rb = 16 * ct + fr; const int sa = SA ? ((ra >> 3) & 7) : 0, sb = SB ? ((rb >> 3) & 7) : 0;
    const LAS unsigned char* pa = A + ra * PB * 2; const LAS unsigned char* pb = Bt + rb * PB * 2;
    acc = mma(*(const LAS bf16x8*)(pa + ((fq ^ sa) << 4)), *(const LAS bf16x8*)(pb + ((fq ^ sb) << 4)), acc);
    acc = mma(*(const LAS bf16x8*)(pa + (((fq + 4) ^ sa) << 4)), *(const LAS bf16x8*)(pb + (((fq + 4) ^ sb) << 4)), acc);
    return acc;
}
}
__device__ __forceinline__ void phase_rc1(const Frame& F) {
    using namespace rc;
    const bf16* Z = (const bf16*)(F.ws + WS_Z); const bf16* AA = (const bf16*)(F.ws + WS_AA); bf16* BVg = (bf16*)(F.ws + WS_BV);
    const float* LD = (const float*)(F.ws + WS_XN); bf16* RWg = (bf16*)(F.ws + WS_RW); bf16* Y0g = (bf16*)(F.ws + WS_Y0); bf16* Pg = (bf16*)(F.ws + WS_P); bf16* QTg = (bf16*)(F.ws + WS_QT);
    LAS unsigned char* L = F.lds; LAS float* F1 = (LAS float*)(L + O_F1); LAS float* F2 = (LAS float*)(L + O_F2); LAS float* G63 = (LAS float*)(L + O_G63);
    const int tid = F.tid, lane = F.lane, wave = F.wave, fr = lane & 15, fq = lane >> 4;
    const int t = tid >> 3, c8 = tid & 7;
    __syncthreads();
    for (int i = tid; i < (4 * 16 * 64 + 2 * 64 * 64) / 16; i += 512) *(LAS u32x4*)(L + O_TI + 16 * i) = (u32x4){0u, 0u, 0u, 0u};
    const int bh = F.vcu >> 2, b = bh >> 3, h = bh & 7;
    struct RcIn { f32x4 l0, l1, t0, t1; };
#define RC_LOADIN(x_, ch_) { const size_t mr_ = (size_t)b * SEQ + 64 * (ch_) + t; \
        x_.l0 = *(const f32x4*)(LD + mr_ * 512 + h * 64 + 8 * c8); x_.l1 = *(const f32x4*)(LD + mr_ * 512 + h * 64 + 8 * c8 + 4); \
        const float* ts_ = LD + ((size_t)b * SEQ + 64 * (ch_) + lane) * 512 + h * 64 + 8 * wave; x_.t0 = *(const f32x4*)ts_; x_.t1 = *(const f32x4*)(ts_ + 4); }
    RcIn cur, nxt; RC_LOADIN(cur, (F.vcu & 3))
    for (int j = 0; j < 16; ++j) {
        const int ch = (F.vcu & 3) + 4 * j, u = bh * 64 + ch; const size_t m0 = (size_t)b * SEQ + 64 * ch;
        bf16* rwu = RWg + (size_t)u * 4096; bf16* y0u = Y0g + (size_t)u * 4096; bf16* pu = Pg + (size_t)u * 4096; bf16* qtu = QTg + (size_t)u * 4096;
        const size_t mrow = m0 + t;
        const bf16* zrow = Z + mrow * RWW + h * 64 + 8 * c8;
        const u32x4 wr_ = *(const u32x4*)(zrow), wk_ = *(const u32x4*)(zrow + 512), wv_ = *(const u32x4*)(zrow + 1024);
        u32x4 pr_ = (u32x4){0u, 0u, 0u, 0u}, pk_ = pr_, pv_ = pr_;
        if ((ch | t) != 0) { pr_ = *(const u32x4*)(zrow - RWW); pk_ = *(const u32x4*)(zrow - RWW + 512); pv_ = *(const u32x4*)(zrow - RWW + 1024); }
        const u32x4 wa_ = *(const u32x4*)(AA + mrow * 512 + h * 64 + 8 * c8);
        float mur[8], muk[8], muv_[8], kkw[8], kaw[8], rkw[8];
        ld8f(F.in[6] + h * 64 + 8 * c8, mur); ld8f(F.in[6] + 512 + h * 64 + 8 * c8, muk); ld8f(F.in[6] + 1024 + h * 64 + 8 * c8, muv_);
        ld8f(F.in[12] + h * 64 + 8 * c8, kkw); ld8f(F.in[13] + h * 64 + 8 * c8, kaw); ld8f(F.in[14] + h * 64 + 8 * c8, rkw);
        float ld[8]; ld[0] = cur.l0[0]; ld[1] = cur.l0[1]; ld[2] = cur.l0[2]; ld[3] = cur.l0[3]; ld[4] = cur.l1[0]; ld[5] = cur.l1[1]; ld[6] = cur.l1[2]; ld[7] = cur.l1[3];
        LAS float* G63p = G63 + (j & 1) * 64;
        { float xs[8] = {cur.t0[0], cur.t0[1], cur.t0[2], cur.t0[3], cur.t1[0], cur.t1[1], cur.t1[2], cur.t1[3]};
#pragma unroll
          for (int i = 0; i < 8; ++i) { float x = xs[i];
#define RC_SCAN(ctrl, rm) x += __builtin_bit_cast(float, __builtin_amdgcn_update_dpp(0, __builtin_bit_cast(int, x), ctrl, rm, 0xf, false))
              RC_SCAN(0x111, 0xf); RC_SCAN(0x112, 0xf); RC_SCAN(0x114, 0xf); RC_SCAN(0x118, 0xf); RC_SCAN(0x142, 0xa); RC_SCAN(0x143, 0xc);
#undef RC_SCAN
              F2[lane * PF2 + 8 * wave + i] = x; if (lane == 63) G63p[8 * wave + i] = x; } }
        __syncthreads();
        { float r[8], k[8], v[8], kk[8], bb[8], aa[8]; unpack8(wr_, r); unpack8(wk_, k); unpack8(wv_, v); unpack8(wa_, aa);
          { float q_[8];
            unpack8(pr_, q_);
#pragma unroll
            for (int i = 0; i < 8; ++i) r[i] = r[i] + mur[i] * (q_[i] - r[i]);
            unpack8(pk_, q_);
#pragma unroll
            for (int i = 0; i < 8; ++i) k[i] = k[i] + muk[i] * (q_[i] - k[i]);
            unpack8(pv_, q_);
#pragma unroll
            for (int i = 0; i < 8; ++i) v[i] = v[i] + muv_[i] * (q_[i] - v[i]); }
          { float ss = 0.f;
#pragma unroll
            for (int i = 0; i < 8; ++i) { kk[i] = k[i] * kkw[i]; ss += kk[i] * kk[i]; }
            ss = sum8(ss); const float inv = 1.0f / fmaxf(sqrtf(ss), 1e-12f);
#pragma unroll
            for (int i = 0; i < 8; ++i) { kk[i] *= inv; bb[i] = kk[i] * aa[i]; k[i] = k[i] * (1.0f + (aa[i] - 1.0f) * kaw[i]); } }
          { float dt = 0.f;
#pragma unroll
            for (int i = 0; i < 8; ++i) dt += r[i] * k[i] * rkw[i];
            dt = sum8(dt); float bv[8];
#pragma unroll
            for (int i = 0; i < 8; ++i) bv[i] = dt * v[i];
            *(u32x4*)(BVg + mrow * 512 + h * 64 + 8 * c8) = pack8(bv); }
          float kg[8], rg[8], bn[8], kn[8], be[8], ke[8];
#pragma unroll
          for (int i = 0; i < 8; ++i) { const float g = F2[t * PF2 + 8 * c8 + i], g63 = G63p[8 * c8 + i];
              const float eg = __expf(g), egp = __expf(g - ld[i]), en = __expf(-g), ee = __expf(g63 - g);
              kg[i] = kk[i] * egp; rg[i] = r[i] * eg; bn[i] = bb[i] * en; kn[i] = k[i] * en; be[i] = bb[i] * ee; ke[i] = k[i] * ee; }
          const int ro = (t * PB + 8 * c8) * 2;
          *(LAS u32x4*)(L + O_KG + ro) = pack8(kg); *(LAS u32x4*)(L + O_RG + ro) = pack8(rg); *(LAS u32x4*)(L + O_BN + ro) = pack8(bn); *(LAS u32x4*)(L + O_KN + ro) = pack8(kn);
#pragma unroll
          for (int i = 0; i < 8; ++i) { const int to = ((8 * c8 + i) * PB + ((((t >> 3) ^ c8) << 3) | (t & 7))) * 2;
              *(LAS bf16*)(L + O_BET + to) = (bf16)f2bf(be[i]); *(LAS bf16*)(L + O_KET + to) = (bf16)f2bf(ke[i]); *(LAS bf16*)(L + O_VT + to) = (bf16)f2bf(v[i]); } }
        for (int i = tid; i < 2 * MB / 16; i += 512) *(LAS u32x4*)(L + O_WT + 16 * i) = (u32x4){0u, 0u, 0u, 0u};
        __syncthreads();
        { const int rt = wave & 3; const bool isR = wave >= 4; const LAS unsigned char* Am = L + (isR ? O_RG : O_KG);
#pragma unroll
          for (int ct8 = 0; ct8 < 8; ++ct8) { const int ct = ct8 & 3; const bool isK = ct8 >= 4;
              f32x4v acc = {0.f, 0.f, 0.f, 0.f}; acc = tile(Am, L + (isK ? O_KN : O_BN), rt, ct, fr, fq, acc);
              const int j = 16 * ct + fr;
#pragma unroll
              for (int i = 0; i < 4; ++i) { const int tt = 16 * rt + 4 * fq + i; const bool keep = isR ? (j <= tt) : (j < tt); const float val = keep ? acc[i] : 0.f;
                  if (!isR && !isK && rt == ct) F1[tt * 16 + (j & 15)] = val;
                  *(LAS bf16*)(L + (isR ? (isK ? O_ARK : O_ARB) : (isK ? O_AKK : O_AKB)) + (tt * PB + j) * 2) = (bf16)f2bf(val); } } }
        __syncthreads();
        { const int rt = wave >> 1;
#pragma unroll
          for (int cc = 0; cc < 2; ++cc) { const int ct = 2 * (wave & 1) + cc; f32x4v acc = {0.f, 0.f, 0.f, 0.f}; acc = tileS<false, true>(L + O_AKK, L + O_VT, rt, ct, fr, fq, acc);
#pragma unroll
              for (int i = 0; i < 4; ++i) F2[(16 * rt + 4 * fq + i) * PF2 + 16 * ct + fr] = acc[i]; } }
        if (wave >= 2 && wave < 6) {
            const int blk = wave - 2, cidx = lane & 15; const LAS float* cb = F1 + blk * 256; asm volatile("" : "+v"(cb));
            float x[16]; f32x4 ce[4], co[4];
#define RC_FETCH(i_, C_) { _Pragma("unroll") for (int j4 = 0; j4 < ((i_) + 3) / 4; ++j4) C_[j4] = *(volatile const LAS f32x4*)(cb + (i_) * 16 + 4 * j4); }
#define RC_SOLVE(i_, C_) { float acc_ = (cidx == (i_)) ? 1.0f : 0.0f; \
                _Pragma("unroll") for (int j4 = 0; j4 < ((i_) + 3) / 4; ++j4) { _Pragma("unroll") for (int e = 0; e < 4; ++e) if (4 * j4 + e < (i_)) acc_ -= C_[j4][e] * x[4 * j4 + e]; } \
                asm volatile("" : "+v"(acc_)); x[i_] = acc_; }
#define RC_ROW2(i_) { RC_FETCH((i_) + 1, co) RC_SOLVE((i_), ce) if ((i_) + 2 < 16) RC_FETCH((i_) + 2, ce) RC_SOLVE((i_) + 1, co) }
            RC_FETCH(0, ce)
            RC_ROW2(0) RC_ROW2(2) RC_ROW2(4) RC_ROW2(6) RC_ROW2(8) RC_ROW2(10) RC_ROW2(12) RC_ROW2(14)
#undef RC_ROW2
#undef RC_SOLVE
#undef RC_FETCH
            if (lane < 16) {
#pragma unroll
                for (int i = 0; i < 16; ++i) *(LAS bf16*)(L + O_TI + ((blk * 16 + i) * 32 + cidx) * 2) = (bf16)f2bf(x[i]); }
        }
        __syncthreads();
        {
            const int mat = wave >> 2, ct = wave & 3;
            LAS unsigned char* XT = L + (mat == 0 ? O_WT : O_UT); LAS unsigned char* RT = L + O_RT + mat * 4096;
            const int c = 16 * ct + fr;
#pragma unroll 1
            for (int blk = 0; blk < 4; ++blk) {
                { f32x4v acc = {0.f, 0.f, 0.f, 0.f}; acc = tile(L + O_AKB, XT, blk, ct, fr, fq, acc);
                    const int t0 = 16 * blk + 4 * fq; float rv[4];
                    if (mat == 0) {
#pragma unroll
                        for (int i = 0; i < 4; ++i) rv[i] = bflo((unsigned)*(const LAS bf16*)(L + O_KG + ((t0 + i) * PB + c) * 2));
                    } else {
#pragma unroll
                        for (int i = 0; i < 4; ++i) rv[i] = F2[(t0 + i) * PF2 + c]; }
                    u32x2 w; w.x = pk2(rv[0] - acc[0], rv[1] - acc[1]); w.y = pk2(rv[2] - acc[2], rv[3] - acc[3]);
                    *(LAS u32x2*)(RT + (c * 32 + 4 * fq) * 2) = w; }
                asm volatile("s_waitcnt lgkmcnt(0)" ::: "memory");
                const bf16x8 ta = *(const LAS bf16x8*)(L + O_TI + ((blk * 16 + fr) * 32 + 8 * fq) * 2);
                { f32x4v acc = {0.f, 0.f, 0.f, 0.f};
                    acc = mma(ta, *(const LAS bf16x8*)(RT + (c * 32 + 8 * fq) * 2), acc);
                    u32x2 w; w.x = pk2(acc[0], acc[1]); w.y = pk2(acc[2], acc[3]);
                    *(LAS u32x2*)(XT + (c * PB + 16 * blk + 4 * fq) * 2) = w; }
                asm volatile("s_waitcnt lgkmcnt(0)" ::: "memory");
            }
        }
        __syncthreads();
        if (j + 1 < 16) RC_LOADIN(nxt, ch + 4)
        { const int mtx = wave >> 1, hf = wave & 1;
#pragma unroll 1
          for (int rr = 0; rr < 2; ++rr) { const int rt = 2 * hf + rr;
#pragma unroll 2
              for (int ct = 0; ct < 4; ++ct) {
                  const int col = 16 * ct + fr, row0 = 16 * rt + 4 * fq;
                  f32x4v acc = {0.f, 0.f, 0.f, 0.f};
                  if (mtx == 0) {
                      acc = tile(L + O_WT, L + O_ARB, rt, ct, fr, fq, acc);
                      const unsigned long long rgw = *(const LAS unsigned long long*)(L + O_RG + (col * PB + row0) * 2);
                      const float o0 = bflo((unsigned)rgw) - acc[0], o1 = bfhi((unsigned)rgw) - acc[1], o2 = bflo((unsigned)(rgw >> 32)) - acc[2], o3 = bfhi((unsigned)(rgw >> 32)) - acc[3];
                      u32x2 w; w.x = pk2(o0, o1); w.y = pk2(o2, o3); *(u32x2*)(rwu + col * 64 + row0) = w;
                  } else if (mtx == 1) {
                      acc = tileS<true, false>(L + O_VT, L + O_ARK, rt, ct, fr, fq, acc); f32x4v a2 = {0.f, 0.f, 0.f, 0.f}; a2 = tile(L + O_UT, L + O_ARB, rt, ct, fr, fq, a2);
                      { u32x2 w; w.x = pk2(acc[0] - a2[0], acc[1] - a2[1]); w.y = pk2(acc[2] - a2[2], acc[3] - a2[3]); *(u32x2*)(y0u + col * 64 + row0) = w; }
                  } else if (mtx == 2) {
                      acc = tileS<false, true>(L + O_WT, L + O_BET, rt, ct, fr, fq, acc); const float dg = __expf(G63p[col]);
                      const float o0 = (row0 + 0 == col ? dg : 0.f) - acc[0], o1 = (row0 + 1 == col ? dg : 0.f) - acc[1], o2 = (row0 + 2 == col ? dg : 0.f) - acc[2], o3 = (row0 + 3 == col ? dg : 0.f) - acc[3];
                      u32x2 w; w.x = pk2(o0, o1); w.y = pk2(o2, o3); *(u32x2*)(pu + col * 64 + row0) = w;
                  } else {
                      acc = tileS<true, true>(L + O_KET, L + O_VT, rt, ct, fr, fq, acc); f32x4v a2 = {0.f, 0.f, 0.f, 0.f}; a2 = tileS<true, false>(L + O_BET, L + O_UT, rt, ct, fr, fq, a2);
                      { u32x2 w; w.x = pk2(acc[0] - a2[0], acc[1] - a2[1]); w.y = pk2(acc[2] - a2[2], acc[3] - a2[3]); *(u32x2*)(qtu + col * 64 + row0) = w; }
                  } } } }
        if (j + 1 < 16) cur = nxt;
    }
#undef RC_LOADIN
    __syncthreads();
}
__device__ __forceinline__ void phase_rc2(const Frame& F) {
    using namespace rc;
    const bf16* Pg = (const bf16*)(F.ws + WS_P); const bf16* QTg = (const bf16*)(F.ws + WS_QT); bf16* SC = (bf16*)(F.ws + WS_SC);
    const int lane = F.lane, wave = F.wave, fr = lane & 15, fq = lane >> 4;
    __syncthreads();
    if (wave == 0) {
        const int bh = F.vcu >> 2, vt = F.vcu & 3; const size_t u0 = (size_t)bh * 64;
        LAS unsigned char* Lw = F.lds;
        f32x4v S[4];
#pragma unroll
        for (int rt = 0; rt < 4; ++rt) S[rt] = (f32x4v){0.f, 0.f, 0.f, 0.f};
        const bf16* pp = Pg + u0 * 4096 + fr * 64 + 8 * fq;
        const bf16* pq = QTg + u0 * 4096 + (16 * vt + fr) * 64 + 4 * fq;
        bf16x8 pr[3][4][2]; u32x2 qr[3][4];
#define RC2_LOAD(slot, c_) do { _Pragma("unroll") for (int rt = 0; rt < 4; ++rt) { _Pragma("unroll") for (int ks = 0; ks < 2; ++ks) pr[slot][rt][ks] = *(const bf16x8*)(pp + (size_t)(c_) * 4096 + rt * 1024 + 32 * ks); \
            qr[slot][rt] = *(const u32x2*)(pq + (size_t)(c_) * 4096 + 16 * rt); } } while (0)
#define RC2_STEP(slot, c_) do { if ((c_) < 64) { bf16* sc = SC + (u0 + (c_)) * 4096 + (16 * vt + fr) * 64 + 4 * fq; \
            _Pragma("unroll") for (int rt = 0; rt < 4; ++rt) { u32x2 w; w.x = pk2(S[rt][0], S[rt][1]); w.y = pk2(S[rt][2], S[rt][3]); \
                *(u32x2*)(sc + 16 * rt) = w; *(LAS u32x2*)(Lw + (fr * PB + 16 * rt + 4 * fq) * 2) = w; } \
            asm volatile("s_waitcnt lgkmcnt(0)" ::: "memory"); \
            const bf16x8 b0 = *(const LAS bf16x8*)(Lw + (fr * PB + 8 * fq) * 2), b1 = *(const LAS bf16x8*)(Lw + (fr * PB + 32 + 8 * fq) * 2); \
            _Pragma("unroll") for (int rt = 0; rt < 4; ++rt) { f32x4v acc = {bflo(qr[slot][rt].x), bfhi(qr[slot][rt].x), bflo(qr[slot][rt].y), bfhi(qr[slot][rt].y)}; \
                acc = mma(pr[slot][rt][0], b0, acc); acc = mma(pr[slot][rt][1], b1, acc); S[rt] = acc; } \
            asm volatile("s_waitcnt lgkmcnt(0)" ::: "memory"); \
            if ((c_) + 3 < 64) RC2_LOAD(slot, (c_) + 3); } } while (0)
        RC2_LOAD(0, 0); RC2_LOAD(1, 1); RC2_LOAD(2, 2);
#pragma unroll 1
        for (int c = 0; c < 66; c += 3) { RC2_STEP(0, c); RC2_STEP(1, c + 1); RC2_STEP(2, c + 2); }
#undef RC2_LOAD
#undef RC2_STEP
    }
    __syncthreads();
}
__device__ __forceinline__ void phase_rc3(const Frame& F) {
    using namespace rc;
    const bf16* RWg = (const bf16*)(F.ws + WS_RW); const bf16* Y0g = (const bf16*)(F.ws + WS_Y0); const bf16* SC = (const bf16*)(F.ws + WS_SC); bf16* Y = (bf16*)(F.ws + WS_Y);
    const int lane = F.lane, fr = lane & 15, fq = lane >> 4;
    const int gw = F.vcu * 8 + F.wave, NGW = F.G * 8;
    for (int it = gw; it < 4096 * 4; it += NGW) {
        const int u = it >> 2, rt = it & 3, bh = u >> 6, ch = u & 63, b = bh >> 3, h = bh & 7;
        const bf16* rwu = RWg + (size_t)u * 4096; const bf16* y0u = Y0g + (size_t)u * 4096; const bf16* sc = SC + (size_t)u * 4096;
        bf16x8 a[2];
#pragma unroll
        for (int ks = 0; ks < 2; ++ks) a[ks] = *(const bf16x8*)(sc + (16 * rt + fr) * 64 + 32 * ks + 8 * fq);
#pragma unroll
        for (int ct = 0; ct < 4; ++ct) { const int tt = 16 * ct + fr, v0 = 16 * rt + 4 * fq;
            const u32x2 y0w = *(const u32x2*)(y0u + tt * 64 + v0); f32x4v acc = {bflo(y0w.x), bfhi(y0w.x), bflo(y0w.y), bfhi(y0w.y)};
#pragma unroll
            for (int ks = 0; ks < 2; ++ks) acc = mma(a[ks], *(const bf16x8*)(rwu + (16 * ct + fr) * 64 + 32 * ks + 8 * fq), acc);
            u32x2 w; w.x = pk2(acc[0], acc[1]); w.y = pk2(acc[2], acc[3]);
            *(u32x2*)(Y + ((size_t)b * SEQ + 64 * ch + tt) * 512 + h * 64 + v0) = w; }
    }
}
__device__ __forceinline__ void phase_rc23(const Frame& F) {
    using namespace rc;
    const bf16* Pg = (const bf16*)(F.ws + WS_P); const bf16* QTg = (const bf16*)(F.ws + WS_QT);
    const bf16* RWg = (const bf16*)(F.ws + WS_RW); const bf16* Y0g = (const bf16*)(F.ws + WS_Y0); bf16* Y = (bf16*)(F.ws + WS_Y);
    const int lane = F.lane, wave = F.wave, fr = lane & 15, fq = lane >> 4;
    volatile LAS unsigned* prog = (volatile LAS unsigned*)(F.lds + LDS_BYTES - 512) + 8;
    constexpr int STRIP = 16 * PB * 2;
    __syncthreads();
    if (F.tid == 0) *prog = 0u;
    __syncthreads();
    const int bh = F.vcu >> 2, vt = F.vcu & 3, b = bh >> 3, h = bh & 7; const size_t u0 = (size_t)bh * 64;
    if (wave == 0) {
        f32x4v S[4];
#pragma unroll
        for (int rt = 0; rt < 4; ++rt) S[rt] = (f32x4v){0.f, 0.f, 0.f, 0.f};
        const bf16* pp = Pg + u0 * 4096 + fr * 64 + 8 * fq;
        const bf16* pq = QTg + u0 * 4096 + (16 * vt + fr) * 64 + 4 * fq;
        bf16x8 pr[3][4][2]; u32x2 qr[3][4];
#define RC2_LOAD(slot, c_) do { _Pragma("unroll") for (int rt = 0; rt < 4; ++rt) { _Pragma("unroll") for (int ks = 0; ks < 2; ++ks) pr[slot][rt][ks] = *(const bf16x8*)(pp + (size_t)(c_) * 4096 + rt * 1024 + 32 * ks); \
            qr[slot][rt] = *(const u32x2*)(pq + (size_t)(c_) * 4096 + 16 * rt); } } while (0)
#define RC2_STEP(slot, c_) do { if ((c_) < 64) { LAS unsigned char* Lw = F.lds + (c_) * STRIP; \
            _Pragma("unroll") for (int rt = 0; rt < 4; ++rt) { u32x2 w; w.x = pk2(S[rt][0], S[rt][1]); w.y = pk2(S[rt][2], S[rt][3]); \
                *(LAS u32x2*)(Lw + (fr * PB + 16 * rt + 4 * fq) * 2) = w; } \
            asm volatile("s_waitcnt lgkmcnt(0)" ::: "memory"); \
            if (lane == 0) *prog = (unsigned)((c_) + 1);                  \
            const bf16x8 b0 = *(const LAS bf16x8*)(Lw + (fr * PB + 8 * fq) * 2), b1 = *(const LAS bf16x8*)(Lw + (fr * PB + 32 + 8 * fq) * 2); \
            _Pragma("unroll") for (int rt = 0; rt < 4; ++rt) { f32x4v acc = {bflo(qr[slot][rt].x), bfhi(qr[slot][rt].x), bflo(qr[slot][rt].y), bfhi(qr[slot][rt].y)}; \
                acc = mma(pr[slot][rt][0], b0, acc); acc = mma(pr[slot][rt][1], b1, acc); S[rt] = acc; } \
            if ((c_) + 3 < 64) RC2_LOAD(slot, (c_) + 3); } } while (0)
        RC2_LOAD(0, 0); RC2_LOAD(1, 1); RC2_LOAD(2, 2);
#pragma unroll 1
        for (int c = 0; c < 66; c += 3) { RC2_STEP(0, c); RC2_STEP(1, c + 1); RC2_STEP(2, c + 2); }
#undef RC2_LOAD
#undef RC2_STEP
    } else {
#pragma unroll 1
        for (int c = wave - 1; c < 64; c += 7) {
            const size_t u = u0 + c; const bf16* rwu = RWg + u * 4096; const bf16* y0u = Y0g + u * 4096; const int v0 = 16 * vt + 4 * fq;
            bf16x8 bq[4][2]; u32x2 y0w[4];
#pragma unroll
            for (int ct = 0; ct < 4; ++ct) { const int tt = 16 * ct + fr;
#pragma unroll
                for (int ks = 0; ks < 2; ++ks) bq[ct][ks] = *(const bf16x8*)(rwu + tt * 64 + 32 * ks + 8 * fq);
                y0w[ct] = *(const u32x2*)(y0u + tt * 64 + v0); }
            while (*prog <= (unsigned)c) __builtin_amdgcn_s_sleep(2);
            const LAS unsigned char* Lw = F.lds + c * STRIP;
            const bf16x8 a0 = *(const LAS bf16x8*)(Lw + (fr * PB + 8 * fq) * 2), a1 = *(const LAS bf16x8*)(Lw + (fr * PB + 32 + 8 * fq) * 2);
#pragma unroll
            for (int ct = 0; ct < 4; ++ct) { const int tt = 16 * ct + fr;
                f32x4v acc = {bflo(y0w[ct].x), bfhi(y0w[ct].x), bflo(y0w[ct].y), bfhi(y0w[ct].y)};
                acc = mma(a0, bq[ct][0], acc); acc = mma(a1, bq[ct][1], acc);
                u32x2 w; w.x = pk2(acc[0], acc[1]); w.y = pk2(acc[2], acc[3]);
                *(u32x2*)(Y + ((size_t)b * SEQ + 64 * c + tt) * 512 + h * 64 + v0) = w; }
        }
    }
    __syncthreads();
}
constexpr int NPHASE = 14;
constexpr int CW_BAR = 4096;
constexpr int MISC_OFF = LDS_BYTES - 256;
#define RLX_AGENT __ATOMIC_RELAXED, __HIP_MEMORY_SCOPE_AGENT
#define XB_TMO      128
#define XB_XCNT(j)  (256  + 64 * (j))
#define XB_XSUB(j)  (1280 + 64 * (j))
#define XB_XGEN(j)  (2304 + 64 * (j))
#define XB_TOP      3328
#define XB_TOPGEN   3392
#define XCD_BAR_WORDS 3456
#define XB_SPIN_CAP (1u << 18)

__device__ __forceinline__ unsigned xb_ld(unsigned* p)              { return __hip_atomic_load(p, __ATOMIC_RELAXED, __HIP_MEMORY_SCOPE_AGENT); }
__device__ __forceinline__ unsigned xb_add(unsigned* p, unsigned v) { return __hip_atomic_fetch_add(p, v, __ATOMIC_RELAXED, __HIP_MEMORY_SCOPE_AGENT); }
__device__ __forceinline__ unsigned xb_xcc_id() { return (unsigned)__builtin_amdgcn_s_getreg((3 << 11) | 20) & 0xFu; }
#define XB_SPIN(cond, bar) do { unsigned _sp = 0; while (cond) { __builtin_amdgcn_s_sleep(1); \
    if ((++_sp & 255u) == 0u) { if (xb_ld(&(bar)[XB_TMO])) break; if (_sp > XB_SPIN_CAP) { atomicAdd(&(bar)[XB_TMO], 1u); break; } } } } while (0)

struct XcdBarrier {
    unsigned* bar; unsigned x;
    volatile LAS unsigned* st;
};

__device__ __forceinline__ XcdBarrier xcd_barrier_post(unsigned* bar, volatile LAS unsigned* st) {
    XcdBarrier b; b.bar = bar; b.x = xb_xcc_id(); b.st = st;
    if (threadIdx.x == 0) (void)xb_add(&bar[XB_XCNT(b.x)], 1u);
    return b;
}
__device__ __forceinline__ void xcd_barrier_complete(unsigned* bar, unsigned x, unsigned& nloc, unsigned& nx) {
    const unsigned G = gridDim.x * gridDim.y * gridDim.z;
    unsigned sum, cnt, mine, sp = 0u;
    for (;;) {
        sum = 0u; cnt = 0u; mine = 0u;
#pragma unroll
        for (unsigned j = 0; j < 16; ++j) { const unsigned c = xb_ld(&bar[XB_XCNT(j)]); sum += c; cnt += (c > 0u) ? 1u : 0u; mine = (j == x) ? c : mine; }
        if (sum == G) break;
        __builtin_amdgcn_s_sleep(1);
        if ((++sp & 255u) == 0u) { if (xb_ld(&bar[XB_TMO])) break; if (sp > XB_SPIN_CAP) { atomicAdd(&bar[XB_TMO], 1u); break; } }
    }
    nloc = mine > 0u ? mine : 1u; nx = cnt > 0u ? cnt : 1u;
}

__device__ __forceinline__ void xcd_barrier(const XcdBarrier& b) {
    asm volatile("s_waitcnt vmcnt(0)" ::: "memory");
    __syncthreads();
    if (threadIdx.x == 0) {
        unsigned* bar = b.bar;
        __builtin_amdgcn_s_waitcnt(0);
        unsigned nloc = b.st[0], nx = b.st[1];
        if (nloc == 0u) { xcd_barrier_complete(bar, b.x, nloc, nx); b.st[0] = nloc; b.st[1] = nx; }
        const unsigned old = xb_add(&bar[XB_XSUB(b.x)], 1u);
        const unsigned gen = old / nloc;
        if (old + 1u == (gen + 1u) * nloc) {
            __builtin_amdgcn_fence(__ATOMIC_RELEASE, "agent");
            asm volatile("s_waitcnt vmcnt(0)" ::: "memory");
            const unsigned og = xb_add(&bar[XB_TOP], 1u);
            const unsigned tg = og / nx;
            if (og + 1u == (tg + 1u) * nx) xb_add(&bar[XB_TOPGEN], 1u);
            else XB_SPIN(xb_ld(&bar[XB_TOPGEN]) == tg, bar);
            __builtin_amdgcn_fence(__ATOMIC_ACQUIRE, "agent");
            xb_add(&bar[XB_XGEN(b.x)], 1u);
            asm volatile("s_waitcnt vmcnt(0)" ::: "memory");
        } else {
            XB_SPIN(xb_ld(&bar[XB_XGEN(b.x)]) == gen, bar);
            __builtin_amdgcn_fence(__ATOMIC_ACQUIRE, "agent");
            asm volatile("s_waitcnt vmcnt(0)" ::: "memory");
        }
    }
    __syncthreads();
}

template <class Epi> __device__ __forceinline__ void run_gemm(const Frame& F, const bf16* A, const bf16* Bt, int N, int K, const Epi& E) {
    pg8::Gemm g{A, Bt, T, N, K}; pg8::StaticOrder S; S.init(T, N, F.G, (int)blockIdx.x);
    pg8::gemm_phase<Epi, pg8::StaticOrder, true, true>(F.lds, g, S, E);
}
__global__ void __launch_bounds__(512, 2) mega(Args args) {
    extern __shared__ __attribute__((aligned(16))) unsigned char lds_raw[];
    Frame F;
    F.lds = (LAS unsigned char*)lds_raw; F.tid = threadIdx.x; F.lane = F.tid & 63; F.wave = __builtin_amdgcn_readfirstlane(F.tid >> 6);
    F.G = gridDim.x; { const int bx = blockIdx.x; F.vcu = (F.G % 8 == 0) ? (bx % 8) * (F.G / 8) + bx / 8 : bx; }
#pragma unroll
    for (int i = 0; i < 23; ++i) F.in[i] = args.in[i];
    F.out = args.out; F.ws = args.ws;
    unsigned char* ws = args.ws;
    const int lo = args.ph_lo, hi = args.ph_hi;
    for (int u = F.tid; u < 512 / 4; u += 512) ((LAS unsigned*)(F.lds + LDS_BYTES - 512))[u] = 0u;
    __syncthreads();
    XcdBarrier bar = xcd_barrier_post((unsigned*)(ws + WS_CTL) + CW_BAR, (volatile LAS unsigned*)(F.lds + MISC_OFF) + 8);
#define IN(k) (lo <= (k) && (k) < hi)
#define SEAM(k) do { if (IN(k) && IN((k) + 1)) xcd_barrier(bar); } while (0)
    if (IN(0)) phase_p0(F);
    SEAM(0);
    if (IN(1)) { EpiInProj E{(bf16*)(ws + WS_Q), (bf16*)(ws + WS_K), (bf16*)(ws + WS_V), (bf16*)(ws + WS_QI), (bf16*)(ws + WS_KI), (bf16*)(ws + WS_Z), (bf16*)F.out, (float*)(ws + WS_WI), F.in[3], F.in[4]};
        run_gemm(F, (const bf16*)(ws + WS_XN), (const bf16*)(ws + WS_WIN), NPROJ, 1024, E); }
    SEAM(1);
    if (IN(2)) phase_idx(F);
    if (IN(3)) phase_pr1(F);
    SEAM(3);
    if (IN(4)) { const bf16* A12 = (const bf16*)(ws + WS_A12); const bf16* WL = (const bf16*)(ws + WS_WL);
        { EpiLoraAll E{(float*)(ws + WS_XN), (bf16*)(ws + WS_AA), (bf16*)(ws + WS_GG), F.in[7], F.in[9]}; run_gemm(F, A12, WL, 1536, LK, E); } }
    if (IN(6)) phase_attn(F);
    SEAM(6);
    if (IN(7)) { phase_rc1(F); xcd_barrier(bar); phase_rc23(F); }
    SEAM(7);
    if (IN(8)) phase_post(F);
    SEAM(8);
    if (IN(9)) { EpiBranchFused E{(const bf16*)F.out, (bf16*)(ws + WS_MRG)}; run_gemm(F, (const bf16*)(ws + WS_YA2), (const bf16*)(ws + WS_WBA), 1024, 1024, E); }
    SEAM(10);
    if (IN(11)) { EpiOut E{F.in[0], F.out, (bf16*)(ws + WS_XN), (float*)(ws + WS_SSQ)}; run_gemm(F, (const bf16*)(ws + WS_MRG), (const bf16*)(ws + WS_WO), 1024, 1024, E); }
    SEAM(11);
    if (IN(12)) { EpiGateUp E{(const float*)(ws + WS_SSQ), (bf16*)(ws + WS_ACT)}; run_gemm(F, (const bf16*)(ws + WS_XN), (const bf16*)(ws + WS_WGU), 2 * FFH, 1024, E); }
    SEAM(12);
    if (IN(13)) { EpiDown E{F.out, (const bf16*)(ws + WS_XN)}; run_gemm(F, (const bf16*)(ws + WS_ACT), (const bf16*)(ws + WS_WD), 1024, FFH, E); }
#undef IN
}

extern "C" void kernel_launch(void* const* d_in, const int* in_sizes, int n_in, void* d_out, int out_size, void* d_ws, size_t ws_size, hipStream_t stream) {
    static int grid = 0;
    if (grid == 0) {
        if (n_in != 23 || in_sizes[0] != T * DM || out_size != T * DM || ws_size < WS_END) { fprintf(stderr, "kernel_launch: unexpected shapes (n_in %d, x %d, out %d, ws %zu)\n", n_in, n_in > 0 ? in_sizes[0] : -1, out_size, ws_size); grid = -1; return; }
        if (hipFuncSetAttribute((const void*)mega, hipFuncAttributeMaxDynamicSharedMemorySize, LDS_BYTES) != hipSuccess) { fprintf(stderr, "kernel_launch: hipFuncSetAttribute failed\n"); grid = -1; return; }
        grid = 256;
    }
    if (grid < 0) return;
    Args a{};
    for (int i = 0; i < 23; ++i) a.in[i] = (const float*)d_in[i];
    a.out = (float*)d_out; a.ws = (unsigned char*)d_ws;
    if (hipMemsetAsync((char*)d_ws + WS_CTL, 0, 32 * 1024  , stream) != hipSuccess) { fprintf(stderr, "kernel_launch: memset failed\n"); return; }
    a.ph_lo = 0; a.ph_hi = NPHASE;
    hipLaunchKernelGGL(mega, dim3(grid), dim3(512), LDS_BYTES, stream, a);
}
```

Before: 1.856 ms.

## Batch epilogue loads, add triple-buffered DMA attention and permlane-widened stores

Several independent changes go into the fused decoder kernel. GEMM epilogues now issue all of their gate, residual and SSQ loads before use. Cross-lane reductions use permlane16/32 swaps instead of shfl_xor. The sparse-attention K/V tiles are staged with global_load_lds triple buffering, and the bias table is prepadded so lookups need no clamps. RWKV chunk outputs are written as 16-byte stores via permlane16 swaps, and the group-norm loop prefetches its next rows. These changes aim to hide global memory latency and reduce instruction count, at the cost of more registers and LDS and more complex waitcnt bookkeeping.

```diff
diff --git a/kernel.hip b/kernel.hip
--- a/kernel.hip
+++ b/kernel.hip
@@ -212,6 +212,11 @@
 __device__ __forceinline__ void ld8f(const float* p, float (&v)[8]) { const f32x4 a = *(const f32x4*)p, b = *(const f32x4*)(p + 4); v[0] = a[0]; v[1] = a[1]; v[2] = a[2]; v[3] = a[3]; v[4] = b[0]; v[5] = b[1]; v[6] = b[2]; v[7] = b[3]; }
 __device__ __forceinline__ void st8f(float* p, const float (&v)[8]) { *(f32x4*)p = (f32x4){v[0], v[1], v[2], v[3]}; *(f32x4*)(p + 4) = (f32x4){v[4], v[5], v[6], v[7]}; }
 
+__device__ __forceinline__ float xsum_fq(float s) {
+    { unsigned a = __builtin_bit_cast(unsigned, s), b = a; asm volatile("" : "+v"(b)); const auto r = __builtin_amdgcn_permlane16_swap(a, b, false, false); const unsigned r0 = r[0], r1 = r[1]; s = __builtin_bit_cast(float, r0) + __builtin_bit_cast(float, r1); }
+    { unsigned a = __builtin_bit_cast(unsigned, s), b = a; asm volatile("" : "+v"(b)); const auto r = __builtin_amdgcn_permlane32_swap(a, b, false, false); const unsigned r0 = r[0], r1 = r[1]; s = __builtin_bit_cast(float, r0) + __builtin_bit_cast(float, r1); }
+    return s;
+}
 struct EpiInProj {
     static constexpr bool PERM = true, AFTER_DRAIN = false; static constexpr int MID_T = 0;
     bf16 *Q, *K, *V, *QI, *KI, *Z, *G; float* WI; const float *qg, *kg;
@@ -229,7 +234,7 @@
                     float ss = 0.f;
 #pragma unroll
                     for (int i = 0; i < 8; ++i) ss += a0[i] * a0[i] + a1[i] * a1[i];
-                    ss += __shfl_xor(ss, 16); ss += __shfl_xor(ss, 32);
+                    ss = xsum_fq(ss);
                     const float rs = rsqrtf(ss * (1.0f / 64.0f) + 1e-6f) * osc;
 #pragma unroll
                     for (int i = 0; i < 8; ++i) { a0[i] *= rs * g0[i]; a1[i] *= rs * g1[i]; }
@@ -312,28 +317,38 @@
         const bf16* gb = G + (size_t)(u.pm * 256 + wr * 64 + fr) * 2048 + u.pn * 256 + wc * 32 + 8 * fq;
         asm volatile("" : "+v"(gb));
 #pragma unroll
-        for (int ai = 0; ai < 2; ++ai)
-#pragma unroll
-            for (int m = 0; m < 4; ++m) { const bf16* gp = gb + (size_t)(ai * 128 + m * 16) * 2048;
-#pragma unroll
-                for (int bj = 0; bj < 2; ++bj) { float g[8]; unpack8(*(const u32x4*)(gp + bj * 128), g);
+        for (int ai = 0; ai < 2; ++ai) { u32x4 gw[4][2];
+#pragma unroll
+            for (int m = 0; m < 4; ++m)
+#pragma unroll
+                for (int bj = 0; bj < 2; ++bj) gw[m][bj] = *(const u32x4*)(gb + (size_t)(ai * 128 + m * 16) * 2048 + bj * 128);
+#pragma unroll
+            for (int m = 0; m < 4; ++m)
+#pragma unroll
+                for (int bj = 0; bj < 2; ++bj) { float g[8]; unpack8(gw[m][bj], g);
                     acc[ai][bj][m][0] = acc[ai][bj][m][0] * (pg8::f32x4){g[0], g[1], g[2], g[3]}; acc[ai][bj][m][1] = acc[ai][bj][m][1] * (pg8::f32x4){g[4], g[5], g[6], g[7]}; }
-                asm volatile("" ::: "memory"); }
+            asm volatile("" ::: "memory"); }
     }
     __device__ __forceinline__ void operator()(EPI_ARGS) const {
         const int row0 = u.pm * 256 + wr * 64 + fr, c0 = u.pn * 256 + wc * 32 + 8 * fq;
 #pragma unroll
-        for (int ai = 0; ai < 2; ++ai)
+        for (int ai = 0; ai < 2; ++ai) { u32x4 gw[4][2];
+#pragma unroll
+            for (int m = 0; m < 4; ++m)
+#pragma unroll
+                for (int bj = 0; bj < 2; ++bj) gw[m][bj] = *(const u32x4*)(G + (size_t)(row0 + ai * 128 + m * 16) * 2048 + 1024 + c0 + bj * 128);
+            asm volatile("" ::: "memory");
 #pragma unroll
             for (int m = 0; m < 4; ++m)
 #pragma unroll
                 for (int bj = 0; bj < 2; ++bj) {
                     float a[8], g[8]; acc8(acc, ai, bj, m, a); const size_t row = (size_t)(row0 + ai * 128 + m * 16); const int c = c0 + bj * 128;
-                    unpack8(*(const u32x4*)(G + row * 2048 + 1024 + c), g);
+                    unpack8(gw[m][bj], g);
 #pragma unroll
                     for (int i = 0; i < 8; ++i) a[i] = g[i] * a[i];
                     *(u32x4*)(MRG + row * 1024 + c) = pack8(a);
                 }
+            asm volatile("" ::: "memory"); }
     }
 };
 struct EpiOut {
@@ -344,18 +359,27 @@
 #pragma unroll
         for (int ai = 0; ai < 2; ++ai)
 #pragma unroll
-            for (int m = 0; m < 4; ++m) {
+          for (int mp = 0; mp < 4; mp += 2) { f32x4 xw[2][2][2];
+#pragma unroll
+            for (int mi = 0; mi < 2; ++mi)
+#pragma unroll
+                for (int bj = 0; bj < 2; ++bj) { const float* xp = x + (size_t)(row0 + ai * 128 + (mp + mi) * 16) * 1024 + c0 + bj * 128; xw[mi][bj][0] = *(const f32x4*)xp; xw[mi][bj][1] = *(const f32x4*)(xp + 4); }
+            asm volatile("" ::: "memory");
+#pragma unroll
+            for (int mi = 0; mi < 2; ++mi) { const int m = mp + mi;
                 const size_t row = (size_t)(row0 + ai * 128 + m * 16); float ss = 0.f;
 #pragma unroll
                 for (int bj = 0; bj < 2; ++bj) {
-                    float a[8], xv[8]; acc8(acc, ai, bj, m, a); const int c = c0 + bj * 128; ld8f(x + row * 1024 + c, xv);
+                    float a[8]; acc8(acc, ai, bj, m, a); const int c = c0 + bj * 128;
+                    const float xv[8] = {xw[mi][bj][0][0], xw[mi][bj][0][1], xw[mi][bj][0][2], xw[mi][bj][0][3], xw[mi][bj][1][0], xw[mi][bj][1][1], xw[mi][bj][1][2], xw[mi][bj][1][3]};
 #pragma unroll
                     for (int i = 0; i < 8; ++i) { a[i] += xv[i]; ss += a[i] * a[i]; }
                     *(u32x4*)(H1B + row * 1024 + c) = pack8(a);
                 }
-                ss += __shfl_xor(ss, 16); ss += __shfl_xor(ss, 32);
+                ss = xsum_fq(ss);
                 if (fq == 0) SSQ[row * 16 + u.pn * 4 + wc] = ss;
             }
+            asm volatile("" ::: "memory"); }
     }
 };
 struct EpiGateUp {
@@ -363,13 +387,19 @@
     const float* SSQ; bf16* ACT;
     __device__ __forceinline__ void operator()(EPI_ARGS) const {
         const int row0 = u.pm * 256 + wr * 64 + fr, c0 = u.pn * 128 + wc * 32 + 8 * fq;
+        f32x4 sq[2][4];
+#pragma unroll
+        for (int ai = 0; ai < 2; ++ai)
+#pragma unroll
+            for (int m = 0; m < 4; ++m) sq[ai][m] = *(const f32x4*)(SSQ + (size_t)(row0 + ai * 128 + m * 16) * 16 + 4 * fq);
+        asm volatile("" ::: "memory");
 #pragma unroll
         for (int ai = 0; ai < 2; ++ai)
 #pragma unroll
             for (int m = 0; m < 4; ++m) {
                 const size_t row = (size_t)(row0 + ai * 128 + m * 16);
-                const f32x4 s0 = *(const f32x4*)(SSQ + row * 16), s1 = *(const f32x4*)(SSQ + row * 16 + 4), s2 = *(const f32x4*)(SSQ + row * 16 + 8), s3 = *(const f32x4*)(SSQ + row * 16 + 12);
-                const float tot = ((s0[0] + s0[1]) + (s0[2] + s0[3])) + ((s1[0] + s1[1]) + (s1[2] + s1[3])) + ((s2[0] + s2[1]) + (s2[2] + s2[3])) + ((s3[0] + s3[1]) + (s3[2] + s3[3]));
+                const f32x4 s0 = sq[ai][m];
+                const float tot = xsum_fq((s0[0] + s0[1]) + (s0[2] + s0[3]));
                 const float rs = rsqrtf(tot * (1.0f / 1024.0f) + 1e-6f);
                 float gt[8], up[8]; acc8(acc, ai, 0, m, gt); acc8(acc, ai, 1, m, up);
 #pragma unroll
@@ -384,16 +414,22 @@
     __device__ __forceinline__ void operator()(EPI_ARGS) const {
         const int row0 = u.pm * 256 + wr * 64 + fr, c0 = u.pn * 256 + wc * 32 + 8 * fq;
 #pragma unroll
-        for (int ai = 0; ai < 2; ++ai)
+        for (int ai = 0; ai < 2; ++ai) { u32x4 hw[4][2];
 #pragma unroll
             for (int m = 0; m < 4; ++m)
 #pragma unroll
+                for (int bj = 0; bj < 2; ++bj) hw[m][bj] = *(const u32x4*)(H1B + (size_t)(row0 + ai * 128 + m * 16) * 1024 + c0 + bj * 128);
+            asm volatile("" ::: "memory");
+#pragma unroll
+            for (int m = 0; m < 4; ++m)
+#pragma unroll
                 for (int bj = 0; bj < 2; ++bj) {
-                    float a[8], h[8]; acc8(acc, ai, bj, m, a); const size_t off = (size_t)(row0 + ai * 128 + m * 16) * 1024 + c0 + bj * 128; unpack8(*(const u32x4*)(H1B + off), h);
+                    float a[8], h[8]; acc8(acc, ai, bj, m, a); const size_t off = (size_t)(row0 + ai * 128 + m * 16) * 1024 + c0 + bj * 128; unpack8(hw[m][bj], h);
 #pragma unroll
                     for (int i = 0; i < 8; ++i) a[i] += h[i];
                     st8f(out + off, a);
                 }
+            asm volatile("" ::: "memory"); }
     }
 };
 struct WRow { const float* W; int ld, sc, koff, kcnt; };
@@ -561,10 +597,13 @@
     const bf16* Y = (const bf16*)(F.ws + WS_Y); const bf16* GG = (const bf16*)(F.ws + WS_GG); const bf16* BV = (const bf16*)(F.ws + WS_BV); bf16* YA2 = (bf16*)(F.ws + WS_YA2);
     const int gw = F.vcu * 8 + F.wave, NGW = F.G * 8, l = F.lane;
     float lw[8], lb[8]; ld8f(F.in[15] + 8 * l, lw); ld8f(F.in[16] + 8 * l, lb);
+    u32x4 ry[2], rb[2], rg[2];
+#pragma unroll
+    for (int q = 0; q < 2; ++q) { const size_t o = (size_t)(2 * gw + q) * 512 + 8 * l; ry[q] = *(const u32x4*)(Y + o); rb[q] = *(const u32x4*)(BV + o); rg[q] = *(const u32x4*)(GG + o); }
     for (int m0 = 2 * gw; m0 < T; m0 += 2 * NGW) {
-        u32x4 ry[2], rb[2], rg[2];
-#pragma unroll
-        for (int q = 0; q < 2; ++q) { const size_t o = (size_t)(m0 + q) * 512 + 8 * l; ry[q] = *(const u32x4*)(Y + o); rb[q] = *(const u32x4*)(BV + o); rg[q] = *(const u32x4*)(GG + o); }
+        u32x4 ny[2], nb[2], ng[2]; const int mn = m0 + 2 * NGW < T ? m0 + 2 * NGW : m0;
+#pragma unroll
+        for (int q = 0; q < 2; ++q) { const size_t o = (size_t)(mn + q) * 512 + 8 * l; ny[q] = *(const u32x4*)(Y + o); nb[q] = *(const u32x4*)(BV + o); ng[q] = *(const u32x4*)(GG + o); }
 #pragma unroll
         for (int q = 0; q < 2; ++q) {
             float y[8], bv[8], g[8]; unpack8(ry[q], y); unpack8(rb[q], bv); unpack8(rg[q], g);
@@ -581,6 +620,8 @@
             for (int i = 0; i < 8; ++i) y[i] = ((y[i] * rs) * lw[i] + lb[i] + bv[i]) * g[i];
             *(u32x4*)(YA2 + (size_t)(m0 + q) * 1024 + 512 + 8 * l) = pack8(y);
         }
+#pragma unroll
+        for (int q = 0; q < 2; ++q) { ry[q] = ny[q]; rb[q] = nb[q]; rg[q] = ng[q]; }
     }
 }
 #define DPP_ADD(x, ctrl) x += __builtin_bit_cast(float, __builtin_amdgcn_update_dpp(0, __builtin_bit_cast(int, x), ctrl, 0xf, 0xf, true))
@@ -778,7 +819,7 @@
 #define IDX_MMA(acc_, bf_) { _Pragma("unroll") for (int t2 = 0; t2 < 2; ++t2) acc_[t2] = (f32x16){0.f, 0.f, 0.f, 0.f, 0.f, 0.f, 0.f, 0.f, 0.f, 0.f, 0.f, 0.f, 0.f, 0.f, 0.f, 0.f}; \
                 _Pragma("unroll") for (int ks = 0; ks < 4; ++ks) { _Pragma("unroll") for (int t2 = 0; t2 < 2; ++t2) acc_[t2] = __builtin_amdgcn_mfma_f32_32x32x16_bf16(a[ks], bf_[t2][ks], acc_[t2], 0, 0, 0); } }
 #define IDX_EPI(acc_, tb_) { float s_[2][2]; _Pragma("unroll") for (int t2 = 0; t2 < 2; ++t2) { float s0 = 0.f, s1 = 0.f; \
-                _Pragma("unroll") for (int hd = 0; hd < 8; ++hd) { s0 += wv[hd] * relu1(acc_[t2][hd]); s1 += wv[8 + hd] * relu1(acc_[t2][8 + hd]); } s_[t2][0] = s0; s_[t2][1] = s1; } \
+                _Pragma("unroll") for (int hd = 0; hd < 8; ++hd) { s0 = __builtin_fmaf(wv[hd], relu1(acc_[t2][hd]), s0); s1 = __builtin_fmaf(wv[8 + hd], relu1(acc_[t2][8 + hd]), s1); } s_[t2][0] = s0; s_[t2][1] = s1; } \
                 const int ui = 128 * ch + 16 * (tb_) + r;                \
                 srow[ui] = __builtin_bit_cast(unsigned, __builtin_amdgcn_cvt_pkrtz(s_[0][0], s_[1][0])); srow[SEQ / 2 + ui] = __builtin_bit_cast(unsigned, __builtin_amdgcn_cvt_pkrtz(s_[0][1], s_[1][1])); }
             IDX_READ(bfA, 0)
@@ -808,7 +849,7 @@
     }
 }
 namespace att {
-constexpr int L_K = 0, L_V = 16384, L_WS = 32768, L_OST = L_WS + 8 * 256, L_BT = L_OST + 8 * 4096, L_LUT = L_BT + 512, L_END = L_LUT + 256;
+constexpr int L_K = 0, L_V = 24576, L_WS = 49152, L_OST = L_WS + 8 * 256, L_BT = L_OST + 8 * 4096, L_LUT = L_BT + 2048, L_END = L_LUT + 256;
 __device__ __forceinline__ int crow(int r, int hi) { return (r & 3) + 8 * (r >> 2) + 4 * hi; }
 typedef float f32x2_t __attribute__((ext_vector_type(2))); typedef __bf16 bf16x2_t __attribute__((ext_vector_type(2)));
 __device__ __forceinline__ unsigned cvtpk(float lo, float hi) { f32x2_t v = {lo, hi}; bf16x2_t b = __builtin_convertvector(v, bf16x2_t); return __builtin_bit_cast(unsigned, b); }
@@ -828,7 +869,7 @@
     LAS float* wsf = (LAS float*)(lds + L_WS) + wid * 64;
 #define ATT_BAR() asm volatile("s_waitcnt lgkmcnt(0)\n\ts_barrier" ::: "memory")
     __syncthreads();
-    if (tid < 128) { const int bk = t5_bucket(tid); btab[tid] = (relb[bk * 8 + h] - relb[31 * 8 + h]) * LOG2E; }
+    { const int d_ = tid - 128, dd = d_ < 0 ? 0 : (d_ > 127 ? 127 : d_); const int bk = t5_bucket(dd); btab[tid] = (relb[bk * 8 + h] - relb[31 * 8 + h]) * LOG2E; }
     if (tid < 64) ((LAS float*)(lds + L_LUT))[tid] = (((tid >> 2) >> (tid & 3)) & 1) ? 0.f : -1.0e30f;
     const unsigned lutb = (unsigned)(uintptr_t)(lds + L_LUT);
     const size_t mb = (size_t)b * SEQ;
@@ -845,19 +886,25 @@
         const bf16* ksrc = Kg + (mb + lane) * 512 + h * 64 + wid * 8;
         const bf16* vsrc = Vg + (mb + 16 * (wid & 3) + (lane >> 2)) * 512 + h * 64 + (wid >> 2) * 32 + (lane & 3) * 8;
         const unsigned long long* msrc = MASK + (size_t)(b * 64) * SEQ + qw + r32;
-        u32x4 kreg = *(const u32x4*)ksrc, vreg = *(const u32x4*)vsrc;
+#define ATT_DMA(t_, b_) { const bf16* kp_ = ksrc + (size_t)(t_) * 64 * 512; const bf16* vp_ = vsrc + (size_t)(t_) * 64 * 512; \
+            const unsigned kl_ = (unsigned)(uintptr_t)(lds + L_K + (b_) * 8192) + wid * 1024, vl_ = (unsigned)(uintptr_t)(lds + L_V + (b_) * 8192) + wid * 1024; \
+            asm volatile("s_mov_b32 m0, %0\n\tglobal_load_lds_dwordx4 %1, off\n\ts_mov_b32 m0, %2\n\tglobal_load_lds_dwordx4 %3, off" \
+                         :: "s"(kl_), "v"(kp_), "s"(vl_), "v"(vp_) : "memory", "m0"); }
         unsigned long long mw = msrc[0];
         ATT_BAR();
-        *(LAS u32x4*)(lds + L_K + wid * 1024 + lane * 16) = kreg; *(LAS u32x4*)(lds + L_V + wid * 1024 + lane * 16) = vreg;
-        kreg = *(const u32x4*)(ksrc + (size_t)64 * 512); vreg = *(const u32x4*)(vsrc + (size_t)64 * 512);
+        ATT_DMA(0, 0) ATT_DMA(1, 1)
+        asm volatile("s_waitcnt vmcnt(2)" ::: "memory");
+        int bc = 0;
         for (int kt = 0; kt < NT; ++kt) {
-            const int bo = (kt & 1) * 8192;
+            const int bo = bc * 8192, b2 = bc == 0 ? 2 : bc - 1;
             ATT_BAR();
-            unsigned long long mwn = 0ull;
-            if (kt + 1 <= ktw) mwn = msrc[(size_t)(kt + 1) * SEQ];
+            unsigned al = ((unsigned)mw >> (4 * hi) & 0x0F0F0F0Fu) << 4, ah = ((unsigned)(mw >> 32) >> (4 * hi) & 0x0F0F0F0Fu) << 4;
+            asm volatile("" : "+v"(al), "+v"(ah));
+            { const int t2 = kt + 2 < NT ? kt + 2 : NT - 1; ATT_DMA(t2, b2) }
+            const unsigned long long mwn = msrc[(size_t)(kt + 1 < 64 ? kt + 1 : 63) * SEQ];
             if (kt <= ktw) {
                 f32x16 p0, p1;
-                { const unsigned al = ((unsigned)mw >> (4 * hi) & 0x0F0F0F0Fu) << 4, ah = ((unsigned)(mw >> 32) >> (4 * hi) & 0x0F0F0F0Fu) << 4;
+                {
 #pragma unroll
                   for (int g4 = 0; g4 < 4; ++g4) {
                       const f32x4 t0 = *(const LAS f32x4*)(uintptr_t)(lutb + ((al >> (8 * g4)) & 0xFFu)), t1 = *(const LAS f32x4*)(uintptr_t)(lutb + ((ah >> (8 * g4)) & 0xFFu));
@@ -868,10 +915,9 @@
                 for (int d0 = 0; d0 < 4; ++d0) { const bf16x8 b0 = *(const LAS bf16x8*)(kb + d0 * 2048), b1 = *(const LAS bf16x8*)(kb + d0 * 2048 + 512);
                     p0 = __builtin_amdgcn_mfma_f32_32x32x16_bf16(b0, qr[d0], p0, 0, 0, 0); p1 = __builtin_amdgcn_mfma_f32_32x32x16_bf16(b1, qr[d0], p1, 0, 0, 0); }
                 if (64 * kt + 63 + 112 >= qw) {
-                    const int dbase = qw + r32 - 64 * kt - 4 * hi;
-#pragma unroll
-                    for (int r = 0; r < 16; ++r) { const int c = (r & 3) + 8 * (r >> 2); int d0_ = dbase - c, d1_ = d0_ - 32;
-                        d0_ = d0_ < 0 ? 0 : (d0_ > 127 ? 127 : d0_); d1_ = d1_ < 0 ? 0 : (d1_ > 127 ? 127 : d1_); p0[r] += btab[d0_]; p1[r] += btab[d1_]; }
+                    const LAS float* bt = btab + 128 + (qw + r32 - 64 * kt - 4 * hi);
+#pragma unroll
+                    for (int r = 0; r < 16; ++r) { const int c = (r & 3) + 8 * (r >> 2); p0[r] += bt[-c]; p1[r] += bt[-c - 32]; }
                 }
 #pragma unroll
                 for (int r = 0; r < 16; ++r) { p0[r] = __builtin_amdgcn_exp2f(p0[r]); p1[r] = __builtin_amdgcn_exp2f(p1[r]); }
@@ -900,13 +946,10 @@
 #undef PKV
                 }
             }
-            mw = mwn;
-            if (kt + 1 < NT) {
-                const int bn = ((kt + 1) & 1) * 8192;
-                *(LAS u32x4*)(lds + L_K + bn + wid * 1024 + lane * 16) = kreg; *(LAS u32x4*)(lds + L_V + bn + wid * 1024 + lane * 16) = vreg;
-                if (kt + 2 < NT) { kreg = *(const u32x4*)(ksrc + (size_t)(kt + 2) * 64 * 512); vreg = *(const u32x4*)(vsrc + (size_t)(kt + 2) * 64 * 512); }
-            }
-        }
+            mw = mwn; bc = bc == 2 ? 0 : bc + 1;
+            asm volatile("s_waitcnt vmcnt(3)" ::: "memory");
+        }
+        asm volatile("s_waitcnt vmcnt(0)" ::: "memory");
         float rli[16];
 #pragma unroll
         for (int r = 0; r < 16; ++r) rli[r] = __builtin_amdgcn_rcpf(osum[r]);
@@ -921,6 +964,7 @@
     }
     __syncthreads();
 #undef ATT_BAR
+#undef ATT_DMA
 }
 namespace rc {
 constexpr int PB = 72;
@@ -936,7 +980,8 @@
 constexpr int O_G63 = O_F2 + 64 * PF2 * 4;
 constexpr int O_TI = O_G63 + 512;
 constexpr int O_RT = O_TI + 4 * 16 * 64;
-constexpr int O_END = O_RT + 2 * 64 * 64;
+constexpr int O_PAR = O_RT + 2 * 64 * 64;
+constexpr int O_END = O_PAR + 8 * 208;
 static_assert(O_END <= LDS_BYTES - 512, "RC1 LDS map");
 typedef float f32x4v __attribute__((ext_vector_type(4)));
 __device__ __forceinline__ f32x4v mma(bf16x8 a, bf16x8 b, f32x4v c) { return __builtin_amdgcn_mfma_f32_16x16x32_bf16(a, b, c, 0, 0, 0); }
@@ -963,10 +1008,12 @@
     const int t = tid >> 3, c8 = tid & 7;
     __syncthreads();
     for (int i = tid; i < (4 * 16 * 64 + 2 * 64 * 64) / 16; i += 512) *(LAS u32x4*)(L + O_TI + 16 * i) = (u32x4){0u, 0u, 0u, 0u};
+    if (tid < 384) { const int hh_ = (F.vcu >> 2) & 7, c8_ = tid / 48, k_ = tid % 48, vec = k_ >> 3, e_ = k_ & 7;
+        const float* src = vec < 3 ? F.in[6] + 512 * vec : (vec == 3 ? F.in[12] : (vec == 4 ? F.in[13] : F.in[14]));
+        *(LAS float*)(L + O_PAR + c8_ * 208 + k_ * 4) = src[hh_ * 64 + 8 * c8_ + e_]; }
     const int bh = F.vcu >> 2, b = bh >> 3, h = bh & 7;
-    struct RcIn { f32x4 l0, l1, t0, t1; };
+    struct RcIn { f32x4 t0, t1; };
 #define RC_LOADIN(x_, ch_) { const size_t mr_ = (size_t)b * SEQ + 64 * (ch_) + t; \
-        x_.l0 = *(const f32x4*)(LD + mr_ * 512 + h * 64 + 8 * c8); x_.l1 = *(const f32x4*)(LD + mr_ * 512 + h * 64 + 8 * c8 + 4); \
         const float* ts_ = LD + ((size_t)b * SEQ + 64 * (ch_) + lane) * 512 + h * 64 + 8 * wave; x_.t0 = *(const f32x4*)ts_; x_.t1 = *(const f32x4*)(ts_ + 4); }
     RcIn cur, nxt; RC_LOADIN(cur, (F.vcu & 3))
     for (int j = 0; j < 16; ++j) {
@@ -978,10 +1025,6 @@
         u32x4 pr_ = (u32x4){0u, 0u, 0u, 0u}, pk_ = pr_, pv_ = pr_;
         if ((ch | t) != 0) { pr_ = *(const u32x4*)(zrow - RWW); pk_ = *(const u32x4*)(zrow - RWW + 512); pv_ = *(const u32x4*)(zrow - RWW + 1024); }
         const u32x4 wa_ = *(const u32x4*)(AA + mrow * 512 + h * 64 + 8 * c8);
-        float mur[8], muk[8], muv_[8], kkw[8], kaw[8], rkw[8];
-        ld8f(F.in[6] + h * 64 + 8 * c8, mur); ld8f(F.in[6] + 512 + h * 64 + 8 * c8, muk); ld8f(F.in[6] + 1024 + h * 64 + 8 * c8, muv_);
-        ld8f(F.in[12] + h * 64 + 8 * c8, kkw); ld8f(F.in[13] + h * 64 + 8 * c8, kaw); ld8f(F.in[14] + h * 64 + 8 * c8, rkw);
-        float ld[8]; ld[0] = cur.l0[0]; ld[1] = cur.l0[1]; ld[2] = cur.l0[2]; ld[3] = cur.l0[3]; ld[4] = cur.l1[0]; ld[5] = cur.l1[1]; ld[6] = cur.l1[2]; ld[7] = cur.l1[3];
         LAS float* G63p = G63 + (j & 1) * 64;
         { float xs[8] = {cur.t0[0], cur.t0[1], cur.t0[2], cur.t0[3], cur.t1[0], cur.t1[1], cur.t1[2], cur.t1[3]};
 #pragma unroll
@@ -991,6 +1034,12 @@
 #undef RC_SCAN
               F2[lane * PF2 + 8 * wave + i] = x; if (lane == 63) G63p[8 * wave + i] = x; } }
         __syncthreads();
+        float mur[8], muk[8], muv_[8], kkw[8], kaw[8], rkw[8];
+        { const LAS f32x4* pp_ = (const LAS f32x4*)(L + O_PAR + c8 * 208);
+#define RC_LDP(dst, k_) { const f32x4 a_ = pp_[2 * (k_)], b_ = pp_[2 * (k_) + 1]; dst[0] = a_[0]; dst[1] = a_[1]; dst[2] = a_[2]; dst[3] = a_[3]; dst[4] = b_[0]; dst[5] = b_[1]; dst[6] = b_[2]; dst[7] = b_[3]; }
+          RC_LDP(mur, 0) RC_LDP(muk, 1) RC_LDP(muv_, 2) RC_LDP(kkw, 3) RC_LDP(kaw, 4) RC_LDP(rkw, 5)
+#undef RC_LDP
+        }
         { float r[8], k[8], v[8], kk[8], bb[8], aa[8]; unpack8(wr_, r); unpack8(wk_, k); unpack8(wv_, v); unpack8(wa_, aa);
           { float q_[8];
             unpack8(pr_, q_);
@@ -1017,8 +1066,8 @@
             *(u32x4*)(BVg + mrow * 512 + h * 64 + 8 * c8) = pack8(bv); }
           float kg[8], rg[8], bn[8], kn[8], be[8], ke[8];
 #pragma unroll
-          for (int i = 0; i < 8; ++i) { const float g = F2[t * PF2 + 8 * c8 + i], g63 = G63p[8 * c8 + i];
-              const float eg = __expf(g), egp = __expf(g - ld[i]), en = __expf(-g), ee = __expf(g63 - g);
+          for (int i = 0; i < 8; ++i) { const float g = F2[t * PF2 + 8 * c8 + i], g63 = G63p[8 * c8 + i], gp = t > 0 ? F2[(t - 1) * PF2 + 8 * c8 + i] : 0.f;
+              const float eg = __expf(g), egp = __expf(gp), en = __expf(-g), ee = __expf(g63 - g);
               kg[i] = kk[i] * egp; rg[i] = r[i] * eg; bn[i] = bb[i] * en; kn[i] = k[i] * en; be[i] = bb[i] * ee; ke[i] = k[i] * ee; }
           const int ro = (t * PB + 8 * c8) * 2;
           *(LAS u32x4*)(L + O_KG + ro) = pack8(kg); *(LAS u32x4*)(L + O_RG + ro) = pack8(rg); *(LAS u32x4*)(L + O_BN + ro) = pack8(bn); *(LAS u32x4*)(L + O_KN + ro) = pack8(kn);
@@ -1087,29 +1136,36 @@
         }
         __syncthreads();
         if (j + 1 < 16) RC_LOADIN(nxt, ch + 4)
-        { const int mtx = wave >> 1, hf = wave & 1;
+        { const int mtx = wave >> 1, hf = wave & 1; bf16* outp = mtx == 0 ? rwu : (mtx == 1 ? y0u : (mtx == 2 ? pu : qtu));
 #pragma unroll 1
           for (int rr = 0; rr < 2; ++rr) { const int rt = 2 * hf + rr;
-#pragma unroll 2
-              for (int ct = 0; ct < 4; ++ct) {
+#pragma unroll 1
+              for (int ct2 = 0; ct2 < 4; ct2 += 2) { u32x2 wp[2];
+#pragma unroll
+                for (int e2 = 0; e2 < 2; ++e2) { const int ct = ct2 + e2;
                   const int col = 16 * ct + fr, row0 = 16 * rt + 4 * fq;
-                  f32x4v acc = {0.f, 0.f, 0.f, 0.f};
+                  f32x4v acc = {0.f, 0.f, 0.f, 0.f}; u32x2 w;
                   if (mtx == 0) {
                       acc = tile(L + O_WT, L + O_ARB, rt, ct, fr, fq, acc);
                       const unsigned long long rgw = *(const LAS unsigned long long*)(L + O_RG + (col * PB + row0) * 2);
                       const float o0 = bflo((unsigned)rgw) - acc[0], o1 = bfhi((unsigned)rgw) - acc[1], o2 = bflo((unsigned)(rgw >> 32)) - acc[2], o3 = bfhi((unsigned)(rgw >> 32)) - acc[3];
-                      u32x2 w; w.x = pk2(o0, o1); w.y = pk2(o2, o3); *(u32x2*)(rwu + col * 64 + row0) = w;
+                      w.x = pk2(o0, o1); w.y = pk2(o2, o3);
                   } else if (mtx == 1) {
                       acc = tileS<true, false>(L + O_VT, L + O_ARK, rt, ct, fr, fq, acc); f32x4v a2 = {0.f, 0.f, 0.f, 0.f}; a2 = tile(L + O_UT, L + O_ARB, rt, ct, fr, fq, a2);
-                      { u32x2 w; w.x = pk2(acc[0] - a2[0], acc[1] - a2[1]); w.y = pk2(acc[2] - a2[2], acc[3] - a2[3]); *(u32x2*)(y0u + col * 64 + row0) = w; }
+                      w.x = pk2(acc[0] - a2[0], acc[1] - a2[1]); w.y = pk2(acc[2] - a2[2], acc[3] - a2[3]);
                   } else if (mtx == 2) {
                       acc = tileS<false, true>(L + O_WT, L + O_BET, rt, ct, fr, fq, acc); const float dg = __expf(G63p[col]);
                       const float o0 = (row0 + 0 == col ? dg : 0.f) - acc[0], o1 = (row0 + 1 == col ? dg : 0.f) - acc[1], o2 = (row0 + 2 == col ? dg : 0.f) - acc[2], o3 = (row0 + 3 == col ? dg : 0.f) - acc[3];
-                      u32x2 w; w.x = pk2(o0, o1); w.y = pk2(o2, o3); *(u32x2*)(pu + col * 64 + row0) = w;
+                      w.x = pk2(o0, o1); w.y = pk2(o2, o3);
                   } else {
                       acc = tileS<true, true>(L + O_KET, L + O_VT, rt, ct, fr, fq, acc); f32x4v a2 = {0.f, 0.f, 0.f, 0.f}; a2 = tileS<true, false>(L + O_BET, L + O_UT, rt, ct, fr, fq, a2);
-                      { u32x2 w; w.x = pk2(acc[0] - a2[0], acc[1] - a2[1]); w.y = pk2(acc[2] - a2[2], acc[3] - a2[3]); *(u32x2*)(qtu + col * 64 + row0) = w; }
-                  } } } }
+                      w.x = pk2(acc[0] - a2[0], acc[1] - a2[1]); w.y = pk2(acc[2] - a2[2], acc[3] - a2[3]);
+                  }
+                  wp[e2] = w; }
+                { const auto rx = __builtin_amdgcn_permlane16_swap(wp[0].x, wp[1].x, false, false), ry = __builtin_amdgcn_permlane16_swap(wp[0].y, wp[1].y, false, false);
+                  const int colS = 16 * (ct2 + (fq & 1)) + fr, rowS = 16 * rt + 4 * (fq & ~1);
+                  *(u32x4*)(outp + colS * 64 + rowS) = (u32x4){rx[0], ry[0], rx[1], ry[1]}; }
+              } } }
         if (j + 1 < 16) cur = nxt;
     }
 #undef RC_LOADIN
@@ -1188,7 +1244,7 @@
         bf16x8 pr[3][4][2]; u32x2 qr[3][4];
 #define RC2_LOAD(slot, c_) do { _Pragma("unroll") for (int rt = 0; rt < 4; ++rt) { _Pragma("unroll") for (int ks = 0; ks < 2; ++ks) pr[slot][rt][ks] = *(const bf16x8*)(pp + (size_t)(c_) * 4096 + rt * 1024 + 32 * ks); \
             qr[slot][rt] = *(const u32x2*)(pq + (size_t)(c_) * 4096 + 16 * rt); } } while (0)
-#define RC2_STEP(slot, c_) do { if ((c_) < 64) { LAS unsigned char* Lw = F.lds + (c_) * STRIP; \
+#define RC2_STEP(slot, c_) do { { LAS unsigned char* Lw = F.lds + (c_) * STRIP; \
             _Pragma("unroll") for (int rt = 0; rt < 4; ++rt) { u32x2 w; w.x = pk2(S[rt][0], S[rt][1]); w.y = pk2(S[rt][2], S[rt][3]); \
                 *(LAS u32x2*)(Lw + (fr * PB + 16 * rt + 4 * fq) * 2) = w; } \
             asm volatile("s_waitcnt lgkmcnt(0)" ::: "memory"); \
@@ -1196,31 +1252,40 @@
             const bf16x8 b0 = *(const LAS bf16x8*)(Lw + (fr * PB + 8 * fq) * 2), b1 = *(const LAS bf16x8*)(Lw + (fr * PB + 32 + 8 * fq) * 2); \
             _Pragma("unroll") for (int rt = 0; rt < 4; ++rt) { f32x4v acc = {bflo(qr[slot][rt].x), bfhi(qr[slot][rt].x), bflo(qr[slot][rt].y), bfhi(qr[slot][rt].y)}; \
                 acc = mma(pr[slot][rt][0], b0, acc); acc = mma(pr[slot][rt][1], b1, acc); S[rt] = acc; } \
-            if ((c_) + 3 < 64) RC2_LOAD(slot, (c_) + 3); } } while (0)
+            RC2_LOAD(slot, ((c_) + 3 < 64 ? (c_) + 3 : 63));            \
+            } } while (0)
         RC2_LOAD(0, 0); RC2_LOAD(1, 1); RC2_LOAD(2, 2);
 #pragma unroll 1
-        for (int c = 0; c < 66; c += 3) { RC2_STEP(0, c); RC2_STEP(1, c + 1); RC2_STEP(2, c + 2); }
+        for (int c = 0; c < 63; c += 3) { RC2_STEP(0, c); RC2_STEP(1, c + 1); RC2_STEP(2, c + 2); }
+        RC2_STEP(0, 63);
 #undef RC2_LOAD
 #undef RC2_STEP
     } else {
 #pragma unroll 1
         for (int c = wave - 1; c < 64; c += 7) {
-            const size_t u = u0 + c; const bf16* rwu = RWg + u * 4096; const bf16* y0u = Y0g + u * 4096; const int v0 = 16 * vt + 4 * fq;
-            bf16x8 bq[4][2]; u32x2 y0w[4];
+            const size_t u = u0 + c; const bf16* rwu = RWg + u * 4096; const bf16* y0u = Y0g + u * 4096;
+            const int vq = 16 * vt + 4 * (fq & ~1), sel = fq & 1;
+            bf16x8 bq[4][2]; u32x4 y0l[2];
 #pragma unroll
             for (int ct = 0; ct < 4; ++ct) { const int tt = 16 * ct + fr;
 #pragma unroll
-                for (int ks = 0; ks < 2; ++ks) bq[ct][ks] = *(const bf16x8*)(rwu + tt * 64 + 32 * ks + 8 * fq);
-                y0w[ct] = *(const u32x2*)(y0u + tt * 64 + v0); }
+                for (int ks = 0; ks < 2; ++ks) bq[ct][ks] = *(const bf16x8*)(rwu + tt * 64 + 32 * ks + 8 * fq); }
+#pragma unroll
+            for (int pr = 0; pr < 2; ++pr) y0l[pr] = *(const u32x4*)(y0u + (16 * (2 * pr + sel) + fr) * 64 + vq);
             while (*prog <= (unsigned)c) __builtin_amdgcn_s_sleep(2);
             const LAS unsigned char* Lw = F.lds + c * STRIP;
             const bf16x8 a0 = *(const LAS bf16x8*)(Lw + (fr * PB + 8 * fq) * 2), a1 = *(const LAS bf16x8*)(Lw + (fr * PB + 32 + 8 * fq) * 2);
 #pragma unroll
-            for (int ct = 0; ct < 4; ++ct) { const int tt = 16 * ct + fr;
-                f32x4v acc = {bflo(y0w[ct].x), bfhi(y0w[ct].x), bflo(y0w[ct].y), bfhi(y0w[ct].y)};
-                acc = mma(a0, bq[ct][0], acc); acc = mma(a1, bq[ct][1], acc);
-                u32x2 w; w.x = pk2(acc[0], acc[1]); w.y = pk2(acc[2], acc[3]);
-                *(u32x2*)(Y + ((size_t)b * SEQ + 64 * c + tt) * 512 + h * 64 + v0) = w; }
+            for (int pr = 0; pr < 2; ++pr) {
+                const auto lx = __builtin_amdgcn_permlane16_swap(y0l[pr].x, y0l[pr].z, false, false), ly = __builtin_amdgcn_permlane16_swap(y0l[pr].y, y0l[pr].w, false, false);
+                u32x2 wp[2];
+#pragma unroll
+                for (int e2 = 0; e2 < 2; ++e2) { const int ct = 2 * pr + e2; const unsigned yx = lx[e2], yy = ly[e2];
+                    f32x4v acc = {bflo(yx), bfhi(yx), bflo(yy), bfhi(yy)};
+                    acc = mma(a0, bq[ct][0], acc); acc = mma(a1, bq[ct][1], acc);
+                    wp[e2].x = pk2(acc[0], acc[1]); wp[e2].y = pk2(acc[2], acc[3]); }
+                const auto rx = __builtin_amdgcn_permlane16_swap(wp[0].x, wp[1].x, false, false), ry = __builtin_amdgcn_permlane16_swap(wp[0].y, wp[1].y, false, false);
+                *(u32x4*)(Y + ((size_t)b * SEQ + 64 * c + 16 * (2 * pr + sel) + fr) * 512 + h * 64 + vq) = (u32x4){rx[0], ry[0], rx[1], ry[1]}; }
         }
     }
     __syncthreads();
```

New measurement: 1.769 ms. -4.7%, faster.
